# Kernel optimization log

Measured on AMD Instinct MI355X. Metric: run time of the kernel, lower is better.

Reference implementation:

```python
"""Two consecutive layers of a hybrid diffusion / flow-matching backbone over latent tokens,
with the context as an un-noised prefix of the same trunk.

Inputs:
  x      (BATCH, SEQ, D_MODEL)      noisy latent tokens, flattened grid: row = t // GRID_W, col = t % GRID_W
  c      (BATCH, D_MODEL)           per-sample conditioning (timestep embedding + pooled condition)
  ctx    (BATCH, CTX_LEN, D_MODEL)  context tokens (no grid, no position)
  c_ctx  (D_MODEL,)                 learned constant modulation vector for context tokens
  + learned parameters, stacked over layers (all layers / even layers / odd layers)
Output:
  (BATCH, SEQ, D_MODEL) latent residual stream after DEPTH layers.

Even layers: windowed GQA with per-head sink (8 heads) || 2-D neighbourhood attention (8 heads),
             one combined input projection, concatenated heads, one output projection.
Odd layers:  multi-head latent attention (low-rank KV, decoupled 2-D rotary key).
Every layer: adaLN-modulated pre-RMSNorm sub-layers with gated residuals, then a squared-ReLU MLP.
Context tokens use the same weights, are modulated by c_ctx and read only context tokens;
latent queries read their latent selection plus all context keys in one softmax.
"""
import jax
import jax.numpy as jnp
from jax import lax

D_MODEL = 1024
BATCH = 2
SEQ = 8192
DEPTH = 2

GRID_W = 64
CTX_LEN = 256
HEAD_DIM = 64
A_HEADS = 8
A_KV_HEADS = 2
A_WINDOW = 128
A_BLOCK = 128
B_HEADS = 8
NA_ROWS = 8
NA_COLS = 16
QA_W = A_HEADS * HEAD_DIM
KVA_W = A_KV_HEADS * HEAD_DIM
QKVB_W = B_HEADS * HEAD_DIM
EVEN_SPLITS = (QA_W, QA_W + KVA_W, QA_W + 2 * KVA_W, QA_W + 2 * KVA_W + QKVB_W, QA_W + 2 * KVA_W + 2 * QKVB_W)
EVEN_IN = QA_W + 2 * KVA_W + 3 * QKVB_W
EVEN_OUT = (A_HEADS + B_HEADS) * HEAD_DIM
C_HEADS = 16
C_Q_RANK = 384
C_KV_RANK = 256
C_NOPE = 64
C_ROPE = 32
C_V = 64
C_IN = C_Q_RANK + C_KV_RANK + C_ROPE
C_OUT = C_HEADS * C_V
Q_BLOCK = 128
D_FF = 4 * D_MODEL
N_EVEN = (DEPTH + 1) // 2
N_ODD = DEPTH // 2
ROPE_THETA = 10000.0
NORM_EPS = 1e-6
NEG_INF = -1e30


def rms_norm(x, g):
    xf = x.astype(jnp.float32)
    y = xf * lax.rsqrt(jnp.mean(xf * xf, axis=-1, keepdims=True) + NORM_EPS)
    return (y * g.astype(jnp.float32)).astype(x.dtype)


def modulate(h, shift, scale):
    return h * (1 + scale) + shift


def adaln(cond, w, b):
    m = jax.nn.silu(cond) @ w + b
    return jnp.split(m[:, None, :], 6, axis=-1)


def rope_1d(x, pos):
    half = x.shape[-1] // 2
    inv = ROPE_THETA ** (-jnp.arange(half, dtype=jnp.float32) / half)
    ang = pos.astype(jnp.float32)[:, None] * inv[None, :]
    cos, sin = jnp.cos(ang)[:, None, :], jnp.sin(ang)[:, None, :]
    x1, x2 = x[..., :half], x[..., half:]
    return jnp.concatenate([x1 * cos - x2 * sin, x1 * sin + x2 * cos], axis=-1).astype(x.dtype)


def rope_2d(x, row, col):
    half = x.shape[-1] // 2
    return jnp.concatenate([rope_1d(x[..., :half], row), rope_1d(x[..., half:], col)], axis=-1)


def squared_relu_mlp(h, w1, w2):
    return jnp.square(jax.nn.relu(h @ w1)) @ w2


def ctx_self_attention(q, k, v, scale, sink=None):
    bsz, n, hq, dq = q.shape
    g = k.shape[2]
    r = hq // g
    qg = q.reshape(bsz, n, g, r, dq)
    s = jnp.einsum('bqgrd,bkgd->bgrqk', qg, k, preferred_element_type=jnp.float32) * scale
    if sink is not None:
        sk = jnp.broadcast_to(sink.astype(jnp.float32).reshape(g, r)[None, :, :, None, None], (bsz, g, r, n, 1))
        s = jnp.concatenate([s, sk], axis=-1)
    p = jax.nn.softmax(s, axis=-1)[..., :n].astype(v.dtype)
    o = jnp.einsum('bgrqk,bkgd->bqgrd', p, v)
    return o.reshape(bsz, n, hq * v.shape[-1])


def window_attention(q, k, v, kc, vc, sink):
    bsz, seq, hq, d = q.shape
    g = k.shape[2]
    r = hq // g
    nb = seq // A_BLOCK
    qb = q.reshape(bsz, nb, A_BLOCK, g, r, d)

    def band(t):
        tb = jnp.pad(t.reshape(bsz, nb, A_BLOCK, g, d), ((0, 0), (1, 1), (0, 0), (0, 0), (0, 0)))
        return jnp.concatenate([tb[:, :-2], tb[:, 1:-1], tb[:, 2:]], axis=2)

    kb, vb = band(k), band(v)
    qpos = jnp.arange(seq).reshape(nb, A_BLOCK)
    kpos = (jnp.arange(nb)[:, None] - 1) * A_BLOCK + jnp.arange(3 * A_BLOCK)[None, :]
    valid = ((kpos[:, None, :] >= 0) & (kpos[:, None, :] < seq)
             & (jnp.abs(qpos[:, :, None] - kpos[:, None, :]) <= A_WINDOW))
    scale = d ** -0.5
    s_loc = jnp.einsum('bnqgrd,bnkgd->bngrqk', qb, kb, preferred_element_type=jnp.float32) * scale
    s_loc = jnp.where(valid[None, :, None, None], s_loc, NEG_INF)
    s_ctx = jnp.einsum('bnqgrd,bcgd->bngrqc', qb, kc, preferred_element_type=jnp.float32) * scale
    s_sink = jnp.broadcast_to(sink.astype(jnp.float32).reshape(g, r)[None, None, :, :, None, None],
                              (bsz, nb, g, r, A_BLOCK, 1))
    p = jax.nn.softmax(jnp.concatenate([s_loc, s_ctx, s_sink], axis=-1), axis=-1).astype(v.dtype)
    nloc = 3 * A_BLOCK
    nctx = kc.shape[1]
    o = (jnp.einsum('bngrqk,bnkgd->bnqgrd', p[..., :nloc], vb)
         + jnp.einsum('bngrqc,bcgd->bnqgrd', p[..., nloc:nloc + nctx], vc))
    return o.reshape(bsz, seq, hq * d)


def neighbourhood_attention(q, k, v, kc, vc, rpb, rows_n):
    bsz, _, h, d = q.shape
    kh = min(NA_ROWS, rows_n)
    r = jnp.arange(rows_n)
    row_idx = jnp.clip(r - kh // 2, 0, rows_n - kh)[:, None] + jnp.arange(kh)[None, :]
    cq = jnp.arange(GRID_W)
    c0 = jnp.clip(cq - NA_COLS // 2, 0, GRID_W - NA_COLS)
    col_ok = (cq[None, :] >= c0[:, None]) & (cq[None, :] < c0[:, None] + NA_COLS)
    dri = row_idx - r[:, None] + NA_ROWS - 1
    dci = jnp.clip(cq[None, :] - cq[:, None], 1 - NA_COLS, NA_COLS - 1) + NA_COLS - 1
    bias = rpb.astype(jnp.float32)[:, dri[:, None, :, None], dci[None, :, None, :]]
    bias = jnp.moveaxis(bias, 0, 1)
    qg = q.reshape(bsz, rows_n, GRID_W, h, d)
    kg = k.reshape(bsz, rows_n, GRID_W, h, d)[:, row_idx]
    vg = v.reshape(bsz, rows_n, GRID_W, h, d)[:, row_idx]
    scale = d ** -0.5
    s_loc = jnp.einsum('brqhd,brikhd->brhqik', qg, kg, preferred_element_type=jnp.float32) * scale + bias[None]
    s_loc = jnp.where(col_ok[:, None, :], s_loc, NEG_INF).reshape(bsz, rows_n, h, GRID_W, kh * GRID_W)
    s_ctx = jnp.einsum('brqhd,bchd->brhqc', qg, kc, preferred_element_type=jnp.float32) * scale
    p = jax.nn.softmax(jnp.concatenate([s_loc, s_ctx], axis=-1), axis=-1).astype(v.dtype)
    nloc = kh * GRID_W
    p_loc = p[..., :nloc].reshape(bsz, rows_n, h, GRID_W, kh, GRID_W)
    o = jnp.einsum('brhqik,brikhd->brqhd', p_loc, vg) + jnp.einsum('brhqc,bchd->brqhd', p[..., nloc:], vc)
    return o.reshape(bsz, rows_n * GRID_W, h * d)


def blockwise_dense_attention(q, k, v, kc, vc, scale):
    bsz, seq, h, dq = q.shape
    nb = seq // Q_BLOCK
    kall = jnp.concatenate([kc, k], axis=1)
    vall = jnp.concatenate([vc, v], axis=1)
    qb = jnp.moveaxis(q.reshape(bsz, nb, Q_BLOCK, h, dq), 1, 0)

    def one_block(qblk):
        s = jnp.einsum('bqhd,bkhd->bhqk', qblk, kall, preferred_element_type=jnp.float32) * scale
        p = jax.nn.softmax(s, axis=-1).astype(vall.dtype)
        return jnp.einsum('bhqk,bkhd->bqhd', p, vall)

    o = lax.map(one_block, qb)
    return jnp.moveaxis(o, 0, 1).reshape(bsz, seq, h * v.shape[-1])


def even_mixer(h_lat, h_ctx, row, col, rows_n, w_in, w_out, a_qn, a_kn, a_sink, b_qn, b_kn, b_rpb, need_ctx_out):
    def heads(hh):
        bsz, n, _ = hh.shape
        qa, ka, va, qb, kb, vb = jnp.split(hh @ w_in, EVEN_SPLITS, axis=-1)
        qa = rms_norm(qa.reshape(bsz, n, A_HEADS, HEAD_DIM), a_qn)
        ka = rms_norm(ka.reshape(bsz, n, A_KV_HEADS, HEAD_DIM), a_kn)
        va = va.reshape(bsz, n, A_KV_HEADS, HEAD_DIM)
        qb = rms_norm(qb.reshape(bsz, n, B_HEADS, HEAD_DIM), b_qn)
        kb = rms_norm(kb.reshape(bsz, n, B_HEADS, HEAD_DIM), b_kn)
        vb = vb.reshape(bsz, n, B_HEADS, HEAD_DIM)
        return qa, ka, va, qb, kb, vb

    qa, ka, va, qb, kb, vb = heads(h_lat)
    qa_c, ka_c, va_c, qb_c, kb_c, vb_c = heads(h_ctx)
    qa = rope_2d(qa, row, col)
    ka = rope_2d(ka, row, col)
    o_a = window_attention(qa, ka, va, ka_c, va_c, a_sink)
    o_b = neighbourhood_attention(qb, kb, vb, kb_c, vb_c, b_rpb, rows_n)
    y_lat = jnp.concatenate([o_a, o_b], axis=-1) @ w_out
    y_ctx = None
    if need_ctx_out:
        scale = HEAD_DIM ** -0.5
        oa_c = ctx_self_attention(qa_c, ka_c, va_c, scale, a_sink)
        ob_c = ctx_self_attention(qb_c, kb_c, vb_c, scale)
        y_ctx = jnp.concatenate([oa_c, ob_c], axis=-1) @ w_out
    return y_lat, y_ctx


def mla_project(hh, w_in, qa_norm, kva_norm, w_uq, w_ukv, qn_nope, qn_rope, kn_nope, kn_rope):
    bsz, n, _ = hh.shape
    cq, ckv, kr = jnp.split(hh @ w_in, (C_Q_RANK, C_Q_RANK + C_KV_RANK), axis=-1)
    q = (rms_norm(cq, qa_norm) @ w_uq).reshape(bsz, n, C_HEADS, C_NOPE + C_ROPE)
    kv = (rms_norm(ckv, kva_norm) @ w_ukv).reshape(bsz, n, C_HEADS, C_NOPE + C_V)
    q_nope = rms_norm(q[..., :C_NOPE], qn_nope)
    q_rope = rms_norm(q[..., C_NOPE:], qn_rope)
    k_nope = rms_norm(kv[..., :C_NOPE], kn_nope)
    v = kv[..., C_NOPE:]
    k_rope = rms_norm(kr[:, :, None, :], kn_rope)
    return q_nope, q_rope, k_nope, k_rope, v


def odd_mixer(h_lat, h_ctx, row, col, w_in, qa_norm, kva_norm, w_uq, w_ukv,
              qn_nope, qn_rope, kn_nope, kn_rope, w_out, need_ctx_out):
    q_nope, q_rope, k_nope, k_rope, v = mla_project(h_lat, w_in, qa_norm, kva_norm, w_uq, w_ukv,
                                                    qn_nope, qn_rope, kn_nope, kn_rope)
    q = jnp.concatenate([q_nope, rope_2d(q_rope, row, col)], axis=-1)
    k_rope = rope_2d(k_rope, row, col)
    k = jnp.concatenate([k_nope, jnp.broadcast_to(k_rope, k_nope.shape[:-1] + (C_ROPE,))], axis=-1)
    qc_nope, qc_rope, kc_nope, kc_rope, vc = mla_project(h_ctx, w_in, qa_norm, kva_norm, w_uq, w_ukv,
                                                         qn_nope, qn_rope, kn_nope, kn_rope)
    kc = jnp.concatenate([kc_nope, jnp.broadcast_to(kc_rope, kc_nope.shape[:-1] + (C_ROPE,))], axis=-1)
    scale = (C_NOPE + C_ROPE) ** -0.5
    y_lat = blockwise_dense_attention(q, k, v, kc, vc, scale) @ w_out
    y_ctx = None
    if need_ctx_out:
        qc = jnp.concatenate([qc_nope, qc_rope], axis=-1)
        y_ctx = ctx_self_attention(qc, kc, vc, scale) @ w_out
    return y_lat, y_ctx


def setup_inputs(seed: int = 0) -> dict:
    key = jax.random.key(seed)
    ks = jax.random.split(key, 32)
    f32 = jnp.float32

    def nrm(k, shape, fan_in):
        return jax.random.normal(k, shape, f32) * fan_in ** -0.5

    def gain(k, shape):
        return 1.0 + 0.05 * jax.random.normal(k, shape, f32)

    return {
        'x': jax.random.normal(ks[0], (BATCH, SEQ, D_MODEL), f32),
        'c': jax.random.normal(ks[1], (BATCH, D_MODEL), f32),
        'ctx': jax.random.normal(ks[2], (BATCH, CTX_LEN, D_MODEL), f32),
        'c_ctx': jax.random.normal(ks[3], (D_MODEL,), f32),
        'ada_w': nrm(ks[4], (DEPTH, D_MODEL, 6 * D_MODEL), D_MODEL),
        'ada_b': 0.02 * jax.random.normal(ks[5], (DEPTH, 6 * D_MODEL), f32),
        'norm_mix': gain(ks[6], (DEPTH, D_MODEL)),
        'norm_mlp': gain(ks[7], (DEPTH, D_MODEL)),
        'mlp_w1': nrm(ks[8], (DEPTH, D_MODEL, D_FF), D_MODEL),
        'mlp_w2': nrm(ks[9], (DEPTH, D_FF, D_MODEL), D_FF),
        'e_w_in': nrm(ks[10], (N_EVEN, D_MODEL, EVEN_IN), D_MODEL),
        'e_w_out': nrm(ks[11], (N_EVEN, EVEN_OUT, D_MODEL), EVEN_OUT),
        'a_q_norm': gain(ks[12], (N_EVEN, HEAD_DIM)),
        'a_k_norm': gain(ks[13], (N_EVEN, HEAD_DIM)),
        'a_sink': jax.random.normal(ks[14], (N_EVEN, A_HEADS), f32),
        'b_q_norm': gain(ks[15], (N_EVEN, HEAD_DIM)),
        'b_k_norm': gain(ks[16], (N_EVEN, HEAD_DIM)),
        'b_rpb': 0.1 * jax.random.normal(ks[17], (N_EVEN, B_HEADS, 2 * NA_ROWS - 1, 2 * NA_COLS - 1), f32),
        'o_w_in': nrm(ks[18], (N_ODD, D_MODEL, C_IN), D_MODEL),
        'o_qa_norm': gain(ks[19], (N_ODD, C_Q_RANK)),
        'o_kva_norm': gain(ks[20], (N_ODD, C_KV_RANK)),
        'o_w_uq': nrm(ks[21], (N_ODD, C_Q_RANK, C_HEADS * (C_NOPE + C_ROPE)), C_Q_RANK),
        'o_w_ukv': nrm(ks[22], (N_ODD, C_KV_RANK, C_HEADS * (C_NOPE + C_V)), C_KV_RANK),
        'o_qn_nope': gain(ks[23], (N_ODD, C_NOPE)),
        'o_qn_rope': gain(ks[24], (N_ODD, C_ROPE)),
        'o_kn_nope': gain(ks[25], (N_ODD, C_NOPE)),
        'o_kn_rope': gain(ks[26], (N_ODD, C_ROPE)),
        'o_w_out': nrm(ks[27], (N_ODD, C_OUT, D_MODEL), C_OUT),
    }


def reference(x, c, ctx, c_ctx, ada_w, ada_b, norm_mix, norm_mlp, mlp_w1, mlp_w2,
              e_w_in, e_w_out, a_q_norm, a_k_norm, a_sink, b_q_norm, b_k_norm, b_rpb,
              o_w_in, o_qa_norm, o_kva_norm, o_w_uq, o_w_ukv,
              o_qn_nope, o_qn_rope, o_kn_nope, o_kn_rope, o_w_out):
    seq = x.shape[1]
    rows_n = seq // GRID_W
    t = jnp.arange(seq, dtype=jnp.int32)
    row, col = t // GRID_W, t % GRID_W
    for i in range(DEPTH):
        last = i == DEPTH - 1
        j = i // 2
        sh1, sc1, g1, sh2, sc2, g2 = adaln(c, ada_w[i], ada_b[i])
        csh1, csc1, cg1, csh2, csc2, cg2 = adaln(c_ctx[None, :], ada_w[i], ada_b[i])
        h_lat = modulate(rms_norm(x, norm_mix[i]), sh1, sc1)
        h_ctx = modulate(rms_norm(ctx, norm_mix[i]), csh1, csc1)
        if i % 2 == 0:
            y_lat, y_ctx = even_mixer(h_lat, h_ctx, row, col, rows_n, e_w_in[j], e_w_out[j],
                                      a_q_norm[j], a_k_norm[j], a_sink[j],
                                      b_q_norm[j], b_k_norm[j], b_rpb[j], not last)
        else:
            y_lat, y_ctx = odd_mixer(h_lat, h_ctx, row, col, o_w_in[j], o_qa_norm[j], o_kva_norm[j],
                                     o_w_uq[j], o_w_ukv[j], o_qn_nope[j], o_qn_rope[j],
                                     o_kn_nope[j], o_kn_rope[j], o_w_out[j], not last)
        x = x + g1 * y_lat
        x = x + g2 * squared_relu_mlp(modulate(rms_norm(x, norm_mlp[i]), sh2, sc2), mlp_w1[i], mlp_w2[i])
        if not last:
            ctx = ctx + cg1 * y_ctx
            ctx = ctx + cg2 * squared_relu_mlp(modulate(rms_norm(ctx, norm_mlp[i]), csh2, csc2),
                                               mlp_w1[i], mlp_w2[i])
    return x
```

## Files before the change

### kernel.hip

```cpp
#include <hip/hip_runtime.h>
#include <cstdio>
#include <cstdint>
namespace pg8 {
#define PG8_LAS __attribute__((address_space(3)))
typedef unsigned short bf16_t;
typedef short bf16x8 __attribute__((ext_vector_type(8)));
typedef float f32x4 __attribute__((ext_vector_type(4)));
typedef unsigned u32x4 __attribute__((ext_vector_type(4)));
typedef unsigned u32x2 __attribute__((ext_vector_type(2)));
typedef unsigned u32x6 __attribute__((ext_vector_type(6)));
typedef unsigned u32x16 __attribute__((ext_vector_type(16)));
typedef __bf16 bf16x32 __attribute__((ext_vector_type(32)));
constexpr int BM = 256, BK = 64, HALF = 128, HTB = HALF * BK * 2  , STAGE_BYTES = 8 * HTB, NXCD = 8, WGM = 8;

__host__ __device__ __forceinline__ int lds_byte(int r, int c) { const int st = (r >> 4) * 2 + (c >> 5), rr = r & 15, cc = c & 31, ob = rr * 64 + cc * 2; return st * 1024 + (ob ^ (((ob >> 9) & 1) << 5)); }
__host__ __device__ __forceinline__ void stage_rc(int b, int& R, int& C) { const int st = b / 1024, sb = b % 1024, swz = sb ^ (((sb >> 9) & 1) << 5); R = (st >> 1) * 16 + swz / 64; C = (st & 1) * 32 + (swz % 64) / 2; }
__host__ __device__ __forceinline__ int perm32(int rho) { const int n = rho >> 4, i = rho & 15; return 8 * (i >> 2) + 4 * n + (i & 3); }

struct Unit { int pm, pn, kinfo; };
struct Gemm { const bf16_t* A; const bf16_t* Bt; int M, N, K; };

struct StaticOrder {
    int nM, nN, nwg, G, c, ntK;
    int xtiles, xsh;
    __host__ __device__ void init(int M, int N, int K, int G_, int c_, int extra_rows = 0, int S = 1) { nM = M / BM; nN = N / BM; nwg = nM * nN; G = G_; c = c_; ntK = K / BK;
        xtiles = (extra_rows / BM) * nN; xsh = S; }
    __host__ __device__ bool next(int i, Unit& u) const {
        const long L = (long)i * G + c;
        if (L >= nwg) {
            if (xtiles == 0) return false;
            const int nb = (nwg - c + G - 1) / G;
            const int nbc = c < nwg ? nb : 0;
            const long e = (long)(i - nbc) * G + ((c + G - (nwg % G)) % G);
            if (e >= ((long)xtiles << xsh)) return false;
            const int tile = (int)(e >> xsh), ks = (int)e & ((1 << xsh) - 1), xnt = ntK >> xsh;
            u.pm = nM + tile / nN; u.pn = tile % nN; u.kinfo = (ks * xnt) | (xnt << 8) | (1 << 16); return true;
        }
        int wgid = (int)L; { const int q = nwg / NXCD, r = nwg % NXCD, xcd = wgid % NXCD, off = wgid / NXCD; wgid = (xcd < r ? xcd * (q + 1) : r * (q + 1) + (xcd - r) * q) + off; }
        const int nig = WGM * nN, gid = wgid / nig, fm = gid * WGM, gsz = (nM - fm) < WGM ? (nM - fm) : WGM;
        u.pm = fm + ((wgid % nig) % gsz); u.pn = (wgid % nig) / gsz; u.kinfo = ntK << 8; return true;
    }
    __device__ __forceinline__ void a_ready(const Unit&) const {}
    __device__ __forceinline__ void done(const Unit&) const {}
};

__device__ __forceinline__ unsigned cvt_pk_bf16(float lo, float hi) { unsigned r; asm volatile("v_cvt_pk_bf16_f32 %0, %1, %2" : "=v"(r) : "v"(lo), "v"(hi)); return r; }
__device__ __forceinline__ u32x2 pk4bf(f32x4 y) { u32x2 r; r.x = cvt_pk_bf16(y[0], y[1]); r.y = cvt_pk_bf16(y[2], y[3]); return r; }
__device__ __forceinline__ f32x4 unpk4bf(u32x2 w) { f32x4 r; r[0] = __builtin_bit_cast(float, w.x << 16); r[1] = __builtin_bit_cast(float, w.x & 0xffff0000u); r[2] = __builtin_bit_cast(float, w.y << 16); r[3] = __builtin_bit_cast(float, w.y & 0xffff0000u); return r; }
struct EpiAny {
    static constexpr bool AFTER_DRAIN = false;
    int mode; const float* base; void* out; float* ctxres; const float* gate; int ldc, relu2; PG8_LAS unsigned char* scr = nullptr;
    __device__ __forceinline__ bool perm() const { return mode == 1; }
    __device__ __forceinline__ bool headmode() const { return mode == 3; }
    __device__ __forceinline__ static float xsh(float v, int mask, int lane) { return __builtin_bit_cast(float, __builtin_amdgcn_ds_bpermute((lane ^ mask) << 2, __builtin_bit_cast(int, v))); }
    __device__ __forceinline__ void head_epilogue(const f32x4 (&acc)[2][2][4][2], const Unit& u, int wr, int wc, int fr, int fq) const {
        const int H = 4 * u.pn + wc, kind = relu2, lane = fr + 16 * fq;
        const bool f6 = kind != 0 && base[448] != 0.f;
        const bool f6e = kind == 0 && base[449] != 0.f;
        int cls, gsel; float qs = 1.f;
        if (kind == 0) { const float qq = f6e ? 1.6986436f : 0.125f * 1.4426950408889634f, kq = f6e ? 1.6986436f : 1.f;
                         if (H < 8) { cls = 2; gsel = 0; qs = qq; } else if (H < 10) { cls = 2; gsel = 1; qs = kq; } else if (H < 12) { cls = 0; gsel = 0; }
                         else if (H < 20) { cls = 1; gsel = 2; qs = qq; } else if (H < 28) { cls = 1; gsel = 3; qs = kq; } else { cls = 0; gsel = 0; } }
        else if (kind == 1) { qs = f6 ? 1.5349124f : 0.10206207261596575f * 1.4426950408889634f; if (H < 16) { cls = 1; gsel = 4; } else { cls = 3; gsel = 5; } }
        else { if (H < 16) { cls = 1; gsel = 6; if (f6) qs = 1.5349124f; } else { cls = 0; gsel = 0; } }
        const bool lat = u.pm < 64;
        const bool k6e = f6e && (H == 8 || H == 9 || (H >= 20 && H < 28));
        const bool k6 = (f6 && kind == 2 && H < 16) || k6e;
        bf16_t* O = (bf16_t*)out;
        const int col0 = u.pn * BM + 64 * wc + 8 * fq;
        f32x4 gv[2][2];
#pragma unroll
        for (int bj = 0; bj < 2; ++bj)
#pragma unroll
            for (int n = 0; n < 2; ++n) gv[bj][n] = *(const f32x4*)(base + gsel * 64 + 32 * bj + 8 * fq + 4 * n);
#pragma unroll
        for (int ai = 0; ai < 2; ++ai)
#pragma unroll
            for (int m = 0; m < 4; ++m) {
                const int row = u.pm * BM + ai * HALF + wr * 64 + m * 16 + fr;
                f32x4 v[2][2];
#pragma unroll
                for (int bj = 0; bj < 2; ++bj)
#pragma unroll
                    for (int n = 0; n < 2; ++n) v[bj][n] = acc[ai][bj][m][n];
                if (cls != 0) {
                    float s0 = 0.f, s1 = 0.f;
#pragma unroll
                    for (int n = 0; n < 2; ++n)
#pragma unroll
                        for (int e = 0; e < 4; ++e) { s0 += v[0][n][e] * v[0][n][e]; s1 += v[1][n][e] * v[1][n][e]; }
                    if (cls != 3) { s0 += s1; s0 += xsh(s0, 16, lane); s0 += xsh(s0, 32, lane); s0 = s0 * (1.f / 64.f); s1 = s0; }
                    else { s0 += xsh(s0, 16, lane); s0 += xsh(s0, 32, lane); s1 += xsh(s1, 16, lane); s1 += xsh(s1, 32, lane); s0 *= (1.f / 32.f); s1 *= (1.f / 32.f); }
                    const float r0 = 1.f / sqrtf(s0 + 1e-6f), r1 = 1.f / sqrtf(s1 + 1e-6f);
#pragma unroll
                    for (int n = 0; n < 2; ++n) { v[0][n] = v[0][n] * r0 * gv[0][n]; v[1][n] = v[1][n] * r1 * gv[1][n]; }
                    if (lat && cls == 2) {
                        const int t = row & 8191;
                        u32x4 cw[2][2]; const float sgn = fq < 2 ? -1.f : 1.f;
#pragma unroll
                        for (int bj = 0; bj < 2; ++bj) { const int pos = bj == 0 ? (t >> 6) : (t & 63);
#pragma unroll
                            for (int n = 0; n < 2; ++n) cw[bj][n] = *(const u32x4*)((const unsigned*)gate + pos * 16 + 8 * (fq & 1) + 4 * n); }
#pragma unroll
                        for (int bj = 0; bj < 2; ++bj)
#pragma unroll
                            for (int n = 0; n < 2; ++n) { f32x4 p, c, sn;
#pragma unroll
                                for (int e = 0; e < 4; ++e) { p[e] = xsh(v[bj][n][e], 32, lane); c[e] = __builtin_bit_cast(float, cw[bj][n][e] << 16); sn[e] = __builtin_bit_cast(float, cw[bj][n][e] & 0xffff0000u); }
                                v[bj][n] = v[bj][n] * c + (p * sgn) * sn; }
                    }
                    if (lat && cls == 3) {
                        const int t = row & 8191; const int pos = fq < 2 ? (t >> 6) : (t & 63); const float sgn = (fq & 1) ? 1.f : -1.f;
                        u32x4 cw[2];
#pragma unroll
                        for (int n = 0; n < 2; ++n) cw[n] = *(const u32x4*)((const unsigned*)gate + 2048 + pos * 8 + 4 * n);
#pragma unroll
                        for (int bj = 0; bj < 2; ++bj)
#pragma unroll
                            for (int n = 0; n < 2; ++n) { f32x4 p, c, sn;
#pragma unroll
                                for (int e = 0; e < 4; ++e) { p[e] = xsh(v[bj][n][e], 16, lane); c[e] = __builtin_bit_cast(float, cw[n][e] << 16); sn[e] = __builtin_bit_cast(float, cw[n][e] & 0xffff0000u); }
                                v[bj][n] = v[bj][n] * c + (p * sgn) * sn; }
                    }
                    if (qs != 1.f) {
#pragma unroll
                        for (int bj = 0; bj < 2; ++bj)
#pragma unroll
                            for (int n = 0; n < 2; ++n) v[bj][n] = v[bj][n] * qs; }
                }
                if (k6) {
                    PG8_LAS unsigned char* sw = scr + (wr * 4 + wc) * 1024 + fr * 64;
                    unsigned char* img = (unsigned char*)ctxres + (k6e ? ((size_t)(row >> 6) * 10 + (H < 10 ? H - 8 : H - 18)) : ((size_t)(row >> 6) * 16 + H)) * 3072;
                    const int key = row & 63;
#pragma unroll
                    for (int bj = 0; bj < 2; ++bj) {
                        u32x4 w; w.x = cvt_pk_bf16(v[bj][0][0], v[bj][0][1]); w.y = cvt_pk_bf16(v[bj][0][2], v[bj][0][3]); w.z = cvt_pk_bf16(v[bj][1][0], v[bj][1][1]); w.w = cvt_pk_bf16(v[bj][1][2], v[bj][1][3]);
                        *(PG8_LAS u32x4*)(sw + fq * 16) = w;
                        asm volatile("s_waitcnt lgkmcnt(0)" ::: "memory");
                        if (fq == 0) {
                            const u32x4 a0 = *(PG8_LAS u32x4*)(sw), a1 = *(PG8_LAS u32x4*)(sw + 16), a2 = *(PG8_LAS u32x4*)(sw + 32), a3 = *(PG8_LAS u32x4*)(sw + 48);
                            const u32x16 all = {a0.x, a0.y, a0.z, a0.w, a1.x, a1.y, a1.z, a1.w, a2.x, a2.y, a2.z, a2.w, a3.x, a3.y, a3.z, a3.w};
                            const u32x6 c = __builtin_amdgcn_cvt_scalef32_pk32_fp6_bf16(__builtin_bit_cast(bf16x32, all), 1.0f);
                            *(u32x4*)(img + bj * 1024 + key * 16) = (u32x4){c[0], c[1], c[2], c[3]};
                            *(u32x2*)(img + 2048 + bj * 512 + key * 8) = (u32x2){c[4], c[5]};
                        }
                        asm volatile("s_waitcnt lgkmcnt(0)" ::: "memory");
                    }
                    continue;
                }
                bf16_t* rowp = O + (size_t)row * ldc + col0;
#pragma unroll
                for (int bj = 0; bj < 2; ++bj) { u32x4 w; w.x = cvt_pk_bf16(v[bj][0][0], v[bj][0][1]); w.y = cvt_pk_bf16(v[bj][0][2], v[bj][0][3]); w.z = cvt_pk_bf16(v[bj][1][0], v[bj][1][1]); w.w = cvt_pk_bf16(v[bj][1][2], v[bj][1][3]);
                    *(u32x4*)(rowp + 32 * bj) = w; }
            }
    }
    __device__ __forceinline__ void operator()(const f32x4 (&acc)[2][2][4][2], const Unit& u, int wr, int wc, int fr, int fq) const {
        asm volatile("" : "+v"(fr), "+v"(fq));
        if (mode == 1) {
            bf16_t* O = (bf16_t*)out;
            const int row0 = u.pm * BM + wr * 64 + fr, col0 = u.pn * BM + wc * 32 + 8 * fq;
#pragma unroll
            for (int ai = 0; ai < 2; ++ai)
#pragma unroll
                for (int m = 0; m < 4; ++m) { bf16_t* rowp = O + (size_t)(row0 + ai * HALF + m * 16) * ldc + col0;
#pragma unroll
                    for (int bj = 0; bj < 2; ++bj) { f32x4 v0 = acc[ai][bj][m][0], v1 = acc[ai][bj][m][1];
                        if (relu2) {
#pragma unroll
                            for (int e = 0; e < 4; ++e) { float a = fmaxf(v0[e], 0.f), b = fmaxf(v1[e], 0.f); v0[e] = a * a; v1[e] = b * b; } }
                        u32x4 w; w.x = cvt_pk_bf16(v0[0], v0[1]); w.y = cvt_pk_bf16(v0[2], v0[3]); w.z = cvt_pk_bf16(v1[0], v1[1]); w.w = cvt_pk_bf16(v1[2], v1[3]);
                        *(u32x4*)(rowp + bj * HALF) = w; } }
            return;
        }
        if (mode == 3) { head_epilogue(acc, u, wr, wc, fr, fq); return; }
        const int t0 = u.pm * BM; const bool split = (u.kinfo >> 16) != 0; const int cond = t0 < 8192 ? 0 : (t0 < 16384 ? 1 : 2);
        const int col0 = u.pn * BM + wc * 32 + 4 * fq; const float* g = gate + cond * 6144 + col0;
        f32x4 gv[2][2];
#pragma unroll
        for (int bj = 0; bj < 2; ++bj)
#pragma unroll
            for (int n = 0; n < 2; ++n) gv[bj][n] = *(const f32x4*)(g + bj * HALF + n * 16);
        if (split) {
            const int ks = (u.kinfo & 255) / ((u.kinfo >> 8) & 255);
            float* op = ctxres + (size_t)ks * (512 * 1024) + (size_t)(t0 - 16384) * 1024;
#pragma unroll
            for (int ai = 0; ai < 2; ++ai)
#pragma unroll
                for (int m = 0; m < 4; ++m) { const size_t off = (size_t)(wr * 64 + fr + ai * HALF + m * 16) * 1024 + col0;
#pragma unroll
                    for (int bj = 0; bj < 2; ++bj)
#pragma unroll
                        for (int n = 0; n < 2; ++n) *(f32x4*)(op + off + bj * HALF + n * 16) = gv[bj][n] * acc[ai][bj][m][n]; }
            return;
        }
#define PG8_RES_LOOP(LOADB, STOREO) _Pragma("unroll") for (int ai = 0; ai < 2; ++ai) _Pragma("unroll") for (int m = 0; m < 4; ++m) { const size_t off = (size_t)(wr * 64 + fr + ai * HALF + m * 16) * 1024 + col0; \
            _Pragma("unroll") for (int bj = 0; bj < 2; ++bj) _Pragma("unroll") for (int n = 0; n < 2; ++n) { const size_t o2 = off + bj * HALF + n * 16; f32x4 b; LOADB; const f32x4 y = b + gv[bj][n] * acc[ai][bj][m][n]; STOREO; } }
        if (relu2 == 2) { const float* bp = base + (size_t)t0 * 1024; bf16_t* op = (bf16_t*)out + (size_t)t0 * 1024;
            PG8_RES_LOOP(b = *(const f32x4*)(bp + o2), *(u32x2*)(op + o2) = pk4bf(y)); }
        else if (relu2 == 3) { const bf16_t* bp = (const bf16_t*)base + (size_t)t0 * 1024; bf16_t* op = (bf16_t*)out + (size_t)t0 * 1024;
            PG8_RES_LOOP(const u32x2 w = *(const u32x2*)(bp + o2); b = unpk4bf(w), *(u32x2*)(op + o2) = pk4bf(y)); }
        else { const bf16_t* bp = (const bf16_t*)base + (size_t)t0 * 1024; float* op = (float*)out + (size_t)t0 * 1024;
            PG8_RES_LOOP(const u32x2 w = *(const u32x2*)(bp + o2); b = unpk4bf(w), *(f32x4*)(op + o2) = y); }
#undef PG8_RES_LOOP
    }
};

template <class Epi, class Sched, bool ALIGN_EPI = false, bool SP2 = false>
__device__ __forceinline__ void gemm_phase(PG8_LAS unsigned char* lds, const Gemm g, const Sched& S, const Epi& E, const int tid) {
    const int wid = __builtin_amdgcn_readfirstlane(tid >> 6), lane = tid & 63, wr = wid >> 2, wc = wid & 3, fr = lane & 15, fq = lane >> 4;
    const int K = g.K;
    unsigned voffA[2], voffB[2];
#pragma unroll
    for (int i = 0; i < 2; ++i) { int R, C; stage_rc(tid * 16 + i * 8192, R, C); const int Rb = E.headmode() ? (64 * (R >> 5) + perm32(R & 31)) : (E.perm() ? ((R & ~31) + perm32(R & 31)) : R);
        voffA[i] = (unsigned)(R * K + C) * 2u; voffB[i] = (unsigned)(Rb * K + C) * 2u; }
    const size_t kstep = (size_t)(BK * 2);
    const size_t hstep = (size_t)HALF * K * 2;
    const size_t tstep = 2 * hstep;
    const size_t hstepB = E.headmode() ? (size_t)32 * K * 2 : hstep;
    const unsigned ldsw = (unsigned)wid * 1024u;
    const int aoff = lds_byte(wr * 64 + fr, fq * 8), boff = lds_byte(wc * 32 + fr, fq * 8);
#define PG8_SA(b, h) (((b) * 2 + (h)) * HTB)
#define PG8_SB(b, h) ((4 + (b) * 2 + (h)) * HTB)
#define PG8_STAGE(bufoff, gbase, voff) do { _Pragma("unroll") for (int _i = 0; _i < 2; ++_i) \
        __builtin_amdgcn_global_load_lds((const unsigned*)((const char*)(gbase) + (voff)[_i]), (PG8_LAS unsigned*)(lds + (bufoff) + ldsw + _i * 8192), 16, 0, 0); } while (0)
#define PG8_LDA(dst, b, h) do { _Pragma("unroll") for (int m = 0; m < 4; ++m) _Pragma("unroll") for (int k = 0; k < 2; ++k) dst[m][k] = *(const PG8_LAS bf16x8*)(lds + PG8_SA(b, h) + aoff + m * 2048 + k * 1024); } while (0)
#define PG8_LDB(dst, b, h) do { _Pragma("unroll") for (int n = 0; n < 2; ++n) _Pragma("unroll") for (int k = 0; k < 2; ++k) dst[n][k] = *(const PG8_LAS bf16x8*)(lds + PG8_SB(b, h) + boff + n * 2048 + k * 1024); } while (0)
#define PG8_MMA(ai, bj, At, Bt) do { __builtin_amdgcn_s_setprio(1); _Pragma("unroll") for (int m = 0; m < 4; ++m) _Pragma("unroll") for (int n = 0; n < 2; ++n) _Pragma("unroll") for (int k = 0; k < 2; ++k) \
        acc[ai][bj][m][n] = __builtin_amdgcn_mfma_f32_16x16x32_bf16(Bt[n][k], At[m][k], acc[ai][bj][m][n], 0, 0, 0); __builtin_amdgcn_s_setprio(0); } while (0)
#define PG8_WAIT_V(n) asm volatile("s_waitcnt vmcnt(" #n ")" ::: "memory")
#define PG8_WAIT_L(n) asm volatile("s_waitcnt lgkmcnt(" #n ")" ::: "memory")
#define PG8_BAR __builtin_amdgcn_s_barrier()
#define PG8_SCHED __builtin_amdgcn_sched_barrier(0)
    Unit cur, nxt; int ui = 0;
    if (!S.next(0, cur)) return;
    f32x4 acc[2][2][4][2];
#pragma unroll
    for (int a = 0; a < 2; ++a)
#pragma unroll
        for (int b = 0; b < 2; ++b)
#pragma unroll
            for (int m = 0; m < 4; ++m)
#pragma unroll
                for (int n = 0; n < 2; ++n) acc[a][b][m][n] = (f32x4){0.f, 0.f, 0.f, 0.f};
    bf16x8 At[4][2], B0[2][2], B1[2][2];
    const char* cA = (const char*)g.A + (size_t)cur.pm * tstep + (size_t)(cur.kinfo & 255) * (BK * 2); const char* cB = (const char*)g.Bt + (size_t)cur.pn * tstep + (size_t)(cur.kinfo & 255) * (BK * 2);
    S.a_ready(cur);
    if constexpr (SP2) {
        PG8_STAGE(PG8_SB(0, 0), cB, voffB); PG8_STAGE(PG8_SB(0, 1), cB + hstepB, voffB); PG8_STAGE(PG8_SA(0, 0), cA, voffA); PG8_STAGE(PG8_SA(0, 1), cA + hstep, voffA);
        if (wr == 1) PG8_BAR;
        PG8_WAIT_V(2); PG8_BAR;
        PG8_STAGE(PG8_SB(1, 0), cB + kstep, voffB); PG8_STAGE(PG8_SA(1, 0), cA + kstep, voffA); PG8_STAGE(PG8_SB(1, 1), cB + hstepB + kstep, voffB);
        PG8_WAIT_V(6); PG8_BAR;
    } else {
        PG8_STAGE(PG8_SB(0, 0), cB, voffB); PG8_STAGE(PG8_SA(0, 0), cA, voffA); PG8_STAGE(PG8_SB(0, 1), cB + hstepB, voffB); PG8_STAGE(PG8_SA(0, 1), cA + hstep, voffA);
        if (wr == 1) PG8_BAR;
        PG8_WAIT_V(4); PG8_BAR;
        PG8_STAGE(PG8_SB(1, 0), cB + kstep, voffB); PG8_STAGE(PG8_SA(1, 0), cA + kstep, voffA); PG8_STAGE(PG8_SB(1, 1), cB + hstepB + kstep, voffB);
        PG8_WAIT_V(6); PG8_BAR;
    }
    for (;;) {
        const bool has_next = S.next(ui + 1, nxt);
        const char* nA = has_next ? (const char*)g.A + (size_t)nxt.pm * tstep + (size_t)(nxt.kinfo & 255) * (BK * 2) : cA; const char* nB = has_next ? (const char*)g.Bt + (size_t)nxt.pn * tstep + (size_t)(nxt.kinfo & 255) * (BK * 2) : cB;
        const int nt = (cur.kinfo >> 8) & 255;
        for (int t = 0; t < nt; t += 2) {
            const bool last = (t == nt - 2);
            const char* a1 = cA + (size_t)(t + 1) * kstep;
            const char* a2 = last ? nA : cA + (size_t)(t + 2) * kstep; const char* b2 = last ? nB : cB + (size_t)(t + 2) * kstep;
            const char* a3 = a2 + kstep; const char* b3 = b2 + kstep;
            if (last && has_next) S.a_ready(nxt);
            if constexpr (SP2) {
            PG8_LDB(B0, 0, 0); PG8_LDB(B1, 0, 1); PG8_SCHED; PG8_LDA(At, 0, 0); PG8_STAGE(PG8_SA(1, 1), a1 + hstep, voffA);
            PG8_WAIT_V(8); PG8_WAIT_L(0); PG8_BAR; PG8_MMA(0, 0, At, B0); PG8_MMA(0, 1, At, B1); PG8_BAR; PG8_SCHED;
            PG8_LDA(At, 0, 1); PG8_STAGE(PG8_SB(0, 0), b2, voffB); PG8_STAGE(PG8_SB(0, 1), b2 + hstepB, voffB); PG8_STAGE(PG8_SA(0, 0), a2, voffA);
            PG8_WAIT_V(8); PG8_WAIT_L(0); PG8_BAR; PG8_MMA(1, 0, At, B0); PG8_MMA(1, 1, At, B1); PG8_BAR; PG8_SCHED;
            PG8_LDB(B0, 1, 0); PG8_LDB(B1, 1, 1); PG8_SCHED; PG8_LDA(At, 1, 0); PG8_STAGE(PG8_SA(0, 1), a2 + hstep, voffA);
            PG8_WAIT_V(8); PG8_WAIT_L(0); PG8_BAR; PG8_MMA(0, 0, At, B0); PG8_MMA(0, 1, At, B1); PG8_BAR; PG8_SCHED;
            PG8_LDA(At, 1, 1); PG8_STAGE(PG8_SB(1, 0), b3, voffB); PG8_STAGE(PG8_SB(1, 1), b3 + hstepB, voffB); PG8_STAGE(PG8_SA(1, 0), a3, voffA);
            PG8_WAIT_V(8); PG8_WAIT_L(0); PG8_BAR; PG8_MMA(1, 0, At, B0); PG8_MMA(1, 1, At, B1); PG8_BAR; PG8_SCHED;
            } else {
            PG8_LDB(B0, 0, 0); PG8_SCHED; PG8_LDA(At, 0, 0); PG8_STAGE(PG8_SA(1, 1), a1 + hstep, voffA);
            PG8_WAIT_L(8); PG8_BAR; PG8_WAIT_L(0); PG8_MMA(0, 0, At, B0); PG8_BAR; PG8_SCHED;
            PG8_LDB(B1, 0, 1); PG8_STAGE(PG8_SB(0, 0), b2, voffB);
            PG8_BAR; PG8_WAIT_L(0); PG8_MMA(0, 1, At, B1); PG8_BAR;
            PG8_LDA(At, 0, 1); PG8_STAGE(PG8_SA(0, 0), a2, voffA);
            PG8_BAR; PG8_WAIT_L(0); PG8_MMA(1, 0, At, B0); PG8_BAR; PG8_SCHED;
            PG8_STAGE(PG8_SB(0, 1), b2 + hstepB, voffB);
            PG8_WAIT_V(6); PG8_BAR; PG8_MMA(1, 1, At, B1); PG8_BAR;
            PG8_LDB(B0, 1, 0); PG8_SCHED; PG8_LDA(At, 1, 0); PG8_STAGE(PG8_SA(0, 1), a2 + hstep, voffA);
            PG8_WAIT_L(8); PG8_BAR; PG8_WAIT_L(0); PG8_MMA(0, 0, At, B0); PG8_BAR; PG8_SCHED;
            PG8_LDB(B1, 1, 1); PG8_STAGE(PG8_SB(1, 0), b3, voffB);
            PG8_BAR; PG8_WAIT_L(0); PG8_MMA(0, 1, At, B1); PG8_BAR;
            PG8_LDA(At, 1, 1); PG8_STAGE(PG8_SA(1, 0), a3, voffA);
            PG8_BAR; PG8_WAIT_L(0); PG8_MMA(1, 0, At, B0); PG8_BAR; PG8_SCHED;
            PG8_STAGE(PG8_SB(1, 1), b3 + hstepB, voffB);
            PG8_WAIT_V(6); PG8_BAR; PG8_MMA(1, 1, At, B1); PG8_BAR;
            }
        }
        if constexpr (ALIGN_EPI) { if (wr == 0) PG8_BAR; }
        if constexpr (!Epi::AFTER_DRAIN) { E(acc, cur, wr, wc, fr, fq); S.done(cur); }
        if (!has_next) break;
#pragma unroll
        for (int a = 0; a < 2; ++a)
#pragma unroll
            for (int b = 0; b < 2; ++b)
#pragma unroll
                for (int m = 0; m < 4; ++m)
#pragma unroll
                    for (int n = 0; n < 2; ++n) acc[a][b][m][n] = (f32x4){0.f, 0.f, 0.f, 0.f};
        cur = nxt; cA = nA; cB = nB; ++ui;
        if constexpr (ALIGN_EPI) { if (wr == 1) PG8_BAR; }
    }
    PG8_WAIT_V(0);
    if constexpr (!ALIGN_EPI) { if (wr == 0) PG8_BAR; }
    PG8_BAR;
    if constexpr (Epi::AFTER_DRAIN) { E.fused(acc, cur, wr, wc, fr, fq, lds, wid, lane); S.done(cur); }
#undef PG8_SA
#undef PG8_SB
#undef PG8_STAGE
#undef PG8_LDA
#undef PG8_LDB
#undef PG8_MMA
#undef PG8_WAIT_V
#undef PG8_WAIT_L
#undef PG8_BAR
#undef PG8_SCHED
}
}
namespace att {
#define ATT_LAS __attribute__((address_space(3)))
typedef unsigned short bf16;
typedef short bf16x8 __attribute__((ext_vector_type(8)));
typedef short s16x4 __attribute__((ext_vector_type(4)));
typedef float f32x16 __attribute__((ext_vector_type(16)));
typedef unsigned u32x4 __attribute__((ext_vector_type(4)));
typedef ATT_LAS char lchar;
constexpr int KBUF = 12288, VBUF = 16384;
constexpr int L_K = 0, L_V = 2 * KBUF, L_WS = L_V + 2 * VBUF, L_RPB = L_WS + 2048, L_END = L_RPB + 2048;
constexpr float LOG2E = 1.4426950408889634f;
#define ATT_SBAR() __builtin_amdgcn_sched_barrier(0)
__device__ __forceinline__ int crow(int r, int hi) { return (r & 3) + 8 * (r >> 2) + 4 * hi; }
__device__ __forceinline__ unsigned cvtpk(float lo, float hi) { unsigned r; asm volatile("v_cvt_pk_bf16_f32 %0, %1, %2" : "=v"(r) : "v"(lo), "v"(hi)); return r; }
__device__ __forceinline__ int v_st(int k, int c) { const int kk = (k & ~0xC) | ((k & 4) << 1) | ((k & 8) >> 1); return ((kk >> 3) * 4 + (c >> 5)) * 512 + ((kk & 7) * 32 + (c & 31)) * 2; }
__device__ __forceinline__ int v_rd_base(int lane) { return ((lane & 3) << 3) | (((lane >> 2) & 3) << 6) | (((lane >> 4) & 1) << 5) | (((lane >> 5) & 1) << 8); }
constexpr int v_rd_off(int d0, int ks, int half) { return d0 * 512 + ks * 4096 + half * 2048; }
template <int OFF> __device__ __forceinline__ s16x4 tr_read(unsigned vb) {
  s16x4 r; asm volatile("ds_read_b64_tr_b16 %0, %1 offset:%2" : "=&v"(r) : "v"(vb), "i"(OFF) : "memory"); return r;
}
template <int D0> __device__ __forceinline__ void pv_one(f32x16& od, unsigned vb, bf16x8 pa0, bf16x8 pa1, bf16x8 pa2, bf16x8 pa3) {
  const s16x4 l0 = tr_read<v_rd_off(D0, 0, 0)>(vb), h0 = tr_read<v_rd_off(D0, 0, 1)>(vb), l1 = tr_read<v_rd_off(D0, 1, 0)>(vb), h1 = tr_read<v_rd_off(D0, 1, 1)>(vb);
  const s16x4 l2 = tr_read<v_rd_off(D0, 2, 0)>(vb), h2 = tr_read<v_rd_off(D0, 2, 1)>(vb), l3 = tr_read<v_rd_off(D0, 3, 0)>(vb), h3 = tr_read<v_rd_off(D0, 3, 1)>(vb);
  asm volatile("s_waitcnt lgkmcnt(0)" ::: "memory"); ATT_SBAR();
#define ATT_PK(L, H) (bf16x8){L[0], L[1], L[2], L[3], H[0], H[1], H[2], H[3]}
  od = __builtin_amdgcn_mfma_f32_32x32x16_bf16(pa0, ATT_PK(l0, h0), od, 0, 0, 0);
  od = __builtin_amdgcn_mfma_f32_32x32x16_bf16(pa1, ATT_PK(l1, h1), od, 0, 0, 0);
  od = __builtin_amdgcn_mfma_f32_32x32x16_bf16(pa2, ATT_PK(l2, h2), od, 0, 0, 0);
  od = __builtin_amdgcn_mfma_f32_32x32x16_bf16(pa3, ATT_PK(l3, h3), od, 0, 0, 0);
#undef ATT_PK
}

template <int DKC, class U>
__device__ __forceinline__ void unit(const U& u, lchar* lds, int tid) {
  asm volatile("" : "+v"(tid));
  const int lane = tid & 63, r32 = lane & 31, hi = lane >> 5;
  const int wid = __builtin_amdgcn_readfirstlane(tid >> 6);
  lchar* Kl = lds + L_K; lchar* Vl = lds + L_V;
  ATT_LAS float* ws = (ATT_LAS float*)(lds + L_WS) + wid * 64;
  bf16x8 qr[DKC / 2];
#pragma unroll
  for (int d0 = 0; d0 < DKC / 2; ++d0) qr[d0] = *(const bf16x8*)u.qptr(wid, r32, d0, hi);
  const int vrow = tid >> 3, vch = tid & 7, vst = v_st(vrow, vch * 8);
  const int krow0 = tid & 63, kch0 = tid >> 6;
  const bool k2 = (DKC > 8) && (tid < 64 * (DKC - 8));
  const unsigned vb0 = (unsigned)(uintptr_t)Vl + (unsigned)v_rd_base(lane);
  bf16x8 kst0, kst1 = {}, vstr;
  const int NT = u.nt();
#define ATT_SLOAD(t) do { const long R_ = u.krow(t); kst0 = *(const bf16x8*)u.kptr(R_ + krow0, kch0); if (k2) kst1 = *(const bf16x8*)u.kptr(R_ + krow0, 8 + kch0); \
    vstr = *(const bf16x8*)u.vptr(R_ + vrow, vch); } while (0)
#define ATT_SWRITE(b) do { *(ATT_LAS bf16x8*)(Kl + (b) * KBUF + kch0 * 1024 + krow0 * 16) = kst0; if (k2) *(ATT_LAS bf16x8*)(Kl + (b) * KBUF + (8 + kch0) * 1024 + krow0 * 16) = kst1; \
    *(ATT_LAS bf16x8*)(Vl + (b) * VBUF + vst) = vstr; } while (0)
  float m_reg = -1e30f, l_reg = 0.f; f32x16 o[2]; o[0] = f32x16{}; o[1] = f32x16{};
  ATT_SLOAD(0); ATT_SWRITE(0); __syncthreads();
  for (int t = 0; t < NT; ++t) {
    const int buf = t & 1;
    if (t + 1 < NT) ATT_SLOAD(t + 1);
    if (!u.skip(t, wid)) {
      f32x16 p0 = f32x16{}, p1 = f32x16{};
      { const lchar* kb = Kl + buf * KBUF + hi * 1024 + r32 * 16;
#pragma unroll
        for (int d0 = 0; d0 < DKC / 2; ++d0) {
          const bf16x8 b0 = *(const ATT_LAS bf16x8*)(kb + d0 * 2048);
          const bf16x8 b1 = *(const ATT_LAS bf16x8*)(kb + d0 * 2048 + 512);
          p0 = __builtin_amdgcn_mfma_f32_32x32x16_bf16(b0, qr[d0], p0, 0, 0, 0);
          p1 = __builtin_amdgcn_mfma_f32_32x32x16_bf16(b1, qr[d0], p1, 0, 0, 0); } }
      u.mask(p0, p1, t, wid, r32, hi);
      float pmax = p0[0];
#pragma unroll
      for (int r = 1; r < 16; ++r) pmax = fmaxf(pmax, p0[r]);
#pragma unroll
      for (int r = 0; r < 16; ++r) pmax = fmaxf(pmax, p1[r]);
      { auto rr = __builtin_amdgcn_permlane32_swap(__float_as_uint(pmax), __float_as_uint(pmax), false, false);
        pmax = fmaxf(__uint_as_float(rr[0]), __uint_as_float(rr[1])); }
      const float mn = fmaxf(m_reg, pmax);
      const float alpha = __builtin_amdgcn_exp2f(m_reg - mn);
      m_reg = mn;
#pragma unroll
      for (int r = 0; r < 16; ++r) { p0[r] = __builtin_amdgcn_exp2f(p0[r] - mn); p1[r] = __builtin_amdgcn_exp2f(p1[r] - mn); }
      float ps = 0.f;
#pragma unroll
      for (int r = 0; r < 16; ++r) ps += p0[r];
#pragma unroll
      for (int r = 0; r < 16; ++r) ps += p1[r];
      { auto rr = __builtin_amdgcn_permlane32_swap(__float_as_uint(ps), __float_as_uint(ps), false, false);
        ps = __uint_as_float(rr[0]) + __uint_as_float(rr[1]); }
      l_reg = l_reg * alpha + ps;
      if (__any(alpha < 1.f)) {
        if (hi == 0) ws[r32] = alpha;
        asm volatile("s_waitcnt lgkmcnt(0)" ::: "memory");
#pragma unroll
        for (int r = 0; r < 16; ++r) { const float a = ws[crow(r, hi)]; o[0][r] *= a; o[1][r] *= a; }
      }
      bf16x8 pa0, pa1, pa2, pa3;
#define ATT_PK4(P, BASE, OUT) do { unsigned a0 = cvtpk(P[BASE + 0], P[BASE + 1]), a1 = cvtpk(P[BASE + 2], P[BASE + 3]);   \
    unsigned b0 = cvtpk(P[BASE + 4], P[BASE + 5]), b1 = cvtpk(P[BASE + 6], P[BASE + 7]);                              \
    auto r0 = __builtin_amdgcn_permlane32_swap(a0, b0, false, false); auto r1 = __builtin_amdgcn_permlane32_swap(a1, b1, false, false); \
    u32x4 w = {r0[0], r1[0], r0[1], r1[1]}; OUT = __builtin_bit_cast(bf16x8, w); } while (0)
      ATT_PK4(p0, 0, pa0); ATT_PK4(p0, 8, pa1); ATT_PK4(p1, 0, pa2); ATT_PK4(p1, 8, pa3);
#undef ATT_PK4
      const unsigned vb = vb0 + (unsigned)(buf * VBUF);
      pv_one<0>(o[0], vb, pa0, pa1, pa2, pa3); pv_one<1>(o[1], vb, pa0, pa1, pa2, pa3);
    }
    if (t + 1 < NT) ATT_SWRITE(buf ^ 1);
    __syncthreads();
  }
#undef ATT_SLOAD
#undef ATT_SWRITE
  { const float sk = u.sink(wid); l_reg += __builtin_amdgcn_exp2f(sk - m_reg); }
  if (hi == 0) ws[r32] = l_reg;
  asm volatile("s_waitcnt lgkmcnt(0)" ::: "memory");
  float rli[16];
#pragma unroll
  for (int r = 0; r < 16; ++r) rli[r] = __builtin_amdgcn_rcpf(ws[crow(r, hi)]);
#pragma unroll
  for (int r = 0; r < 16; ++r) { bf16* op = u.orow(wid, crow(r, hi));
    op[r32] = (bf16)(cvtpk(o[0][r] * rli[r], 0.f) & 0xffffu); op[32 + r32] = (bf16)(cvtpk(o[1][r] * rli[r], 0.f) & 0xffffu); }
  asm volatile("s_waitcnt lgkmcnt(0)" ::: "memory");
}

constexpr int ROWS_LAT = 16384;
struct UWin {
  const bf16* QKV; bf16* O; const float* sinkp; int b, n, g, hh; int i0, cnt;
  __device__ __forceinline__ void init() { i0 = (n == 0) ? 2 : 0; cnt = (n == 0 || n == 63) ? 4 : 6; }
  __device__ __forceinline__ int nt() const { return 4 + cnt; }
  __device__ __forceinline__ int kpos0(int t) const { return 128 * (n - 1) + 64 * (i0 + t - 4); }
  __device__ __forceinline__ long krow(int t) const { return t < 4 ? (long)(ROWS_LAT + 256 * b + 64 * t) : (long)(8192 * b + kpos0(t)); }
  __device__ __forceinline__ const bf16* kptr(long row, int ch) const { return QKV + row * 2304 + 512 + 64 * g + ch * 8; }
  __device__ __forceinline__ const bf16* vptr(long row, int ch) const { return QKV + row * 2304 + 640 + 64 * g + ch * 8; }
  __device__ __forceinline__ int head(int wid) const { return 4 * g + 2 * hh + (wid >> 2); }
  __device__ __forceinline__ int qpos0(int wid) const { return 128 * n + 32 * (wid & 3); }
  __device__ __forceinline__ const bf16* qptr(int wid, int r32, int d0, int hi) const { return QKV + (long)(8192 * b + qpos0(wid) + r32) * 2304 + 64 * head(wid) + 16 * d0 + 8 * hi; }
  __device__ __forceinline__ bool skip(int t, int wid) const { if (t < 4) return false; const int k0 = kpos0(t), q0 = qpos0(wid); return (k0 + 63 < q0 - 128) || (k0 > q0 + 31 + 128); }
  __device__ __forceinline__ void mask(f32x16& p0, f32x16& p1, int t, int wid, int r32, int hi) const {
    if (t < 4) return;
    const int dq = kpos0(t) - (qpos0(wid) + r32);
#pragma unroll
    for (int r = 0; r < 16; ++r) { const int d = dq + crow(r, hi); if (d > 128 || d < -128) p0[r] = -INFINITY; if (d + 32 > 128 || d + 32 < -128) p1[r] = -INFINITY; }
  }
  __device__ __forceinline__ float sink(int wid) const { return sinkp[head(wid)] * LOG2E; }
  __device__ __forceinline__ bf16* orow(int wid, int row) const { return O + (long)(8192 * b + qpos0(wid) + row) * 1024 + 64 * head(wid); }
};
struct UNa {
  const bf16* QKV; bf16* O; const ATT_LAS float* rpbl; int b, h, R4; int krlo, nloc;
  __device__ __forceinline__ static int clampi(int v, int lo, int hi_) { return v < lo ? lo : (v > hi_ ? hi_ : v); }
  __device__ __forceinline__ void init() { krlo = clampi(4 * R4 - 4, 0, 120); const int krhi = clampi(4 * R4 - 1, 0, 120) + 7; nloc = krhi - krlo + 1; }
  __device__ __forceinline__ int nt() const { return 4 + nloc; }
  __device__ __forceinline__ long krow(int t) const { return t < 4 ? (long)(ROWS_LAT + 256 * b + 64 * t) : (long)(8192 * b + 64 * (krlo + t - 4)); }
  __device__ __forceinline__ const bf16* kptr(long row, int ch) const { return QKV + row * 2304 + 1280 + 64 * h + ch * 8; }
  __device__ __forceinline__ const bf16* vptr(long row, int ch) const { return QKV + row * 2304 + 1792 + 64 * h + ch * 8; }
  __device__ __forceinline__ int qrow(int wid) const { return 4 * R4 + (wid >> 1); }
  __device__ __forceinline__ const bf16* qptr(int wid, int r32, int d0, int hi) const { return QKV + (long)(8192 * b + 64 * qrow(wid) + 32 * (wid & 1) + r32) * 2304 + 768 + 64 * h + 16 * d0 + 8 * hi; }
  __device__ __forceinline__ bool skip(int t, int wid) const { if (t < 4) return false; const int kr = krlo + t - 4, w0 = clampi(qrow(wid) - 4, 0, 120); return kr < w0 || kr > w0 + 7; }
  __device__ __forceinline__ void mask(f32x16& p0, f32x16& p1, int t, int wid, int r32, int hi) const {
    if (t < 4) return;
    const int kr = krlo + t - 4, qc = 32 * (wid & 1) + r32, c0 = clampi(qc - 8, 0, 48);
    const ATT_LAS float* brow = rpbl + (kr - qrow(wid) + 7) * 31 + 15;
#pragma unroll
    for (int r = 0; r < 16; ++r) {
      { const int kc = crow(r, hi); const bool ok = kc >= c0 && kc < c0 + 16; const float bv = brow[clampi(kc - qc, -15, 15)]; p0[r] = ok ? p0[r] + bv : -INFINITY; }
      { const int kc = 32 + crow(r, hi); const bool ok = kc >= c0 && kc < c0 + 16; const float bv = brow[clampi(kc - qc, -15, 15)]; p1[r] = ok ? p1[r] + bv : -INFINITY; } }
  }
  __device__ __forceinline__ float sink(int) const { return -INFINITY; }
  __device__ __forceinline__ bf16* orow(int wid, int row) const { return O + (long)(8192 * b + 64 * qrow(wid) + 32 * (wid & 1) + row) * 1024 + 512 + 64 * h; }
};
struct UCtx {
  const bf16* QKV; bf16* O; const float* sinkp; int b, hx; int qcol, kcol, vcol, ocol;
  __device__ __forceinline__ void init() { if (hx < 8) { qcol = 64 * hx; kcol = 512 + 64 * (hx >> 2); vcol = 640 + 64 * (hx >> 2); ocol = 64 * hx; }
    else { const int h = hx - 8; qcol = 768 + 64 * h; kcol = 1280 + 64 * h; vcol = 1792 + 64 * h; ocol = 512 + 64 * h; } }
  __device__ __forceinline__ int nt() const { return 4; }
  __device__ __forceinline__ long krow(int t) const { return (long)(ROWS_LAT + 256 * b + 64 * t); }
  __device__ __forceinline__ const bf16* kptr(long row, int ch) const { return QKV + row * 2304 + kcol + ch * 8; }
  __device__ __forceinline__ const bf16* vptr(long row, int ch) const { return QKV + row * 2304 + vcol + ch * 8; }
  __device__ __forceinline__ const bf16* qptr(int wid, int r32, int d0, int hi) const { return QKV + (long)(ROWS_LAT + 256 * b + 32 * wid + r32) * 2304 + qcol + 16 * d0 + 8 * hi; }
  __device__ __forceinline__ bool skip(int, int) const { return false; }
  __device__ __forceinline__ void mask(f32x16&, f32x16&, int, int, int, int) const {}
  __device__ __forceinline__ float sink(int) const { return hx < 8 ? sinkp[hx] * LOG2E : -INFINITY; }
  __device__ __forceinline__ bf16* orow(int wid, int row) const { return O + (long)(ROWS_LAT + 256 * b + 32 * wid + row) * 1024 + ocol; }
};
struct UDense {
  const bf16* Q; const bf16* KV; const bf16* KR; bf16* O; int b, h, qb;
  __device__ __forceinline__ int nt() const { return 132; }
  __device__ __forceinline__ long krow(int t) const { return t < 4 ? (long)(ROWS_LAT + 256 * b + 64 * t) : (long)(8192 * b + 64 * (t - 4)); }
  __device__ __forceinline__ const bf16* kptr(long row, int ch) const { return ch < 8 ? KV + row * 2048 + 64 * h + ch * 8 : KR + row * 32 + (ch - 8) * 8; }
  __device__ __forceinline__ const bf16* vptr(long row, int ch) const { return KV + row * 2048 + 1024 + 64 * h + ch * 8; }
  __device__ __forceinline__ const bf16* qptr(int wid, int r32, int d0, int hi) const { const bf16* qp = Q + (long)(8192 * b + 256 * qb + 32 * wid + r32) * 1536;
    return d0 < 4 ? qp + 64 * h + 16 * d0 + 8 * hi : qp + 1024 + 32 * h + 16 * (d0 - 4) + 8 * hi; }
  __device__ __forceinline__ bool skip(int, int) const { return false; }
  __device__ __forceinline__ void mask(f32x16&, f32x16&, int, int, int, int) const {}
  __device__ __forceinline__ float sink(int) const { return -INFINITY; }
  __device__ __forceinline__ bf16* orow(int wid, int row) const { return O + (long)(8192 * b + 256 * qb + 32 * wid + row) * 1024 + 64 * h; }
};
#undef ATT_SBAR
}
namespace attd {
typedef unsigned short bf16;
using bf16x8 = __attribute__((ext_vector_type(8))) short;
using s16x4 = __attribute__((ext_vector_type(4))) short;
using f32x16 = __attribute__((ext_vector_type(16))) float;
using u32x4 = __attribute__((ext_vector_type(4))) unsigned;
using i32x2 = __attribute__((ext_vector_type(2))) int;
using i32x4 = __attribute__((ext_vector_type(4))) int;
using i32x8 = __attribute__((ext_vector_type(8))) int;
using u32x6 = __attribute__((ext_vector_type(6))) unsigned;
using u32x16 = __attribute__((ext_vector_type(16))) unsigned;
typedef __bf16 bf16x32 __attribute__((ext_vector_type(32)));
constexpr int NW = 8, NT = 132, KSLOT = 5120, VSLOT = 8192;
constexpr int LDS_K = 0, LDS_V = 3 * KSLOT, LDS_WS = LDS_V + 3 * VSLOT, LDS_OST = LDS_WS + NW * 64 * 4, LDS_BYTES = LDS_OST + NW * 4096;
__device__ __forceinline__ int crow(int r, int hi) { return (r & 3) + 8 * (r >> 2) + 4 * hi; }
#define AF_SBAR() __builtin_amdgcn_sched_barrier(0)
__device__ __forceinline__ void glds16(unsigned voff, const void* sbase, unsigned lds_dst) { unsigned keep;
  asm volatile("s_mov_b32 %0, m0\n\ts_mov_b32 m0, %3\n\ts_nop 0\n\tglobal_load_lds_dwordx4 %1, %2\n\ts_mov_b32 m0, %0" : "=&s"(keep) : "v"(voff), "s"(sbase), "s"(lds_dst) : "memory"); }
typedef float f32x2_t __attribute__((ext_vector_type(2))); typedef __bf16 bf16x2_t __attribute__((ext_vector_type(2)));
__device__ __forceinline__ unsigned cvtpk_s(float lo, float hi) { f32x2_t v = {lo, hi}; bf16x2_t b = __builtin_convertvector(v, bf16x2_t); return __builtin_bit_cast(unsigned, b); }
#define AF_WAIT_BAR(N) asm volatile("s_waitcnt vmcnt(" #N ") lgkmcnt(0)\n\ts_barrier" ::: "memory")
typedef __attribute__((address_space(3))) const char* lds_cptr;
typedef short v4i16_t __attribute__((ext_vector_type(4)));
__device__ __forceinline__ i32x8 ld6(lds_cptr p16, lds_cptr p8) { const i32x4 a = *(const __attribute__((address_space(3))) i32x4*)p16; const i32x2 b = *(const __attribute__((address_space(3))) i32x2*)p8;
  return (i32x8){a.x, a.y, a.z, a.w, b.x, b.y, 0, 0}; }
__device__ __forceinline__ s16x4 vtr(lds_cptr p) { return __builtin_bit_cast(s16x4, __builtin_amdgcn_ds_read_tr16_b64_v4i16((__attribute__((address_space(3))) v4i16_t*)p)); }
__device__ __forceinline__ long tile_row(int b, int t) { return t < 4 ? (long)(16384 + 256 * b + 64 * t) : (long)(8192 * b + 64 * (t - 4)); }
__device__ __forceinline__ u32x6 to_fp6(u32x4 a0, u32x4 a1, u32x4 a2, u32x4 a3) { const u32x16 all = {a0.x, a0.y, a0.z, a0.w, a1.x, a1.y, a1.z, a1.w, a2.x, a2.y, a2.z, a2.w, a3.x, a3.y, a3.z, a3.w};
  return __builtin_amdgcn_cvt_scalef32_pk32_fp6_bf16(__builtin_bit_cast(bf16x32, all), 1.0f); }

__device__ __forceinline__ void dense_unit(int b, int h, int qb, const bf16* Q, const bf16* __restrict__ KV, const char* __restrict__ K6N, const char* __restrict__ K6R, bf16* O, char* shm, const int tid) {
  const int lane = tid & 63, r32 = lane & 31, hi = lane >> 5; const int wid = __builtin_amdgcn_readfirstlane(tid >> 6);
  const unsigned lds0 = (unsigned)(uintptr_t)shm;
  float* wsf = (float*)(shm + LDS_WS) + wid * 64;
  const bool wnp = wid < 3 || wid >= 5; const int pc = wnp ? (wid < 3 ? wid : wid - 5) : wid - 3;
  const unsigned voffK = (unsigned)(lane * 16);
  const char* sK = wnp ? K6N + h * 3072 + pc * 1024 : K6R + pc * 1024; const long kts = wnp ? 16 * 3072 : 2048;
  const unsigned voffV = (unsigned)((16 * (wid & 3) + (lane >> 2)) * 2048 + (wid >> 2) * 32 + (lane & 3) * 8) * 2u;
  const char* sV = (const char*)(KV + 1024 + 64 * h);
  const unsigned kdst = lds0 + LDS_K + (wnp ? pc * 1024 : 3072 + pc * 1024), vdst = lds0 + LDS_V + wid * 1024;
#define AF_DMA_K(t, ks) do { const long G_ = tile_row(b, (t)) >> 6; glds16(voffK, sK + G_ * kts, (unsigned)__builtin_amdgcn_readfirstlane(kdst + (ks))); } while (0)
#define AF_DMA_V(t, vs) do { const long R_ = tile_row(b, (t)); glds16(voffV, sV + R_ * 4096, (unsigned)__builtin_amdgcn_readfirstlane(vdst + (vs))); } while (0)
  const lds_cptr shm3 = (lds_cptr)shm;
  const lds_cptr kp16 = shm3 + LDS_K + hi * 1024 + r32 * 16;
  const lds_cptr kp8 = shm3 + LDS_K + 2048 + hi * 512 + r32 * 8;
  const lds_cptr vp0 = shm3 + LDS_V + ((lane >> 4) & 1) * 32 + (lane & 3) * 8 + (4 * hi + ((lane & 15) >> 2)) * 64;
  AF_DMA_K(0, 0); AF_DMA_V(0, 0); AF_DMA_K(1, KSLOT); AF_DMA_K(2, 2 * KSLOT);
  i32x8 qn, qr;
  { const bf16* qp = Q + (long)(8192 * b + 256 * qb + 32 * wid + r32) * 1536; const bf16* qa = qp + 64 * h + 32 * hi; const bf16* qc = qp + 1024 + 32 * h;
    const u32x6 n6 = to_fp6(*reinterpret_cast<const u32x4*>(qa), *reinterpret_cast<const u32x4*>(qa + 8), *reinterpret_cast<const u32x4*>(qa + 16), *reinterpret_cast<const u32x4*>(qa + 24));
    u32x6 r6 = to_fp6(*reinterpret_cast<const u32x4*>(qc), *reinterpret_cast<const u32x4*>(qc + 8), *reinterpret_cast<const u32x4*>(qc + 16), *reinterpret_cast<const u32x4*>(qc + 24));
    if (hi) r6 = (u32x6){0u, 0u, 0u, 0u, 0u, 0u};
    qn = (i32x8){(int)n6[0], (int)n6[1], (int)n6[2], (int)n6[3], (int)n6[4], (int)n6[5], 0, 0}; qr = (i32x8){(int)r6[0], (int)r6[1], (int)r6[2], (int)r6[3], (int)r6[4], (int)r6[5], 0, 0}; }
  float l_reg = 0.f; f32x16 o[2]; o[0] = f32x16{}; o[1] = f32x16{};
  f32x16 pA0, pA1, pB0, pB1; i32x8 kn0, kn1, kr0, kr1;
  int s_prev = 0, s_cur = 0, s_next = 1;
#define AF_ROT() do { s_prev = s_cur; s_cur = s_next; s_next = (s_next == 2) ? 0 : s_next + 1; } while (0)
#define AF_MF(a, b, c) __builtin_amdgcn_mfma_f32_32x32x16_bf16(a, b, c, 0, 0, 0)
#define AF_MX(a, b, c) __builtin_amdgcn_mfma_scale_f32_32x32x64_f8f6f4(a, b, c, 2, 2, 0, 0x7b7b7b7b, 0, 0x7f7f7f7f)
#define AF_EX(v) __builtin_amdgcn_exp2f(v)
  const f32x16 zero16 = f32x16{};
  AF_WAIT_BAR(0);
  { pA0 = AF_MX(ld6(kp16, kp8), qn, zero16); pA1 = AF_MX(ld6(kp16 + 512, kp8 + 256), qn, zero16);
    pA0 = AF_MX(ld6(kp16 + 3072, kp8 + 2048), qr, pA0); pA1 = AF_MX(ld6(kp16 + 3072 + 512, kp8 + 2048 + 256), qr, pA1);
#pragma unroll
    for (int r = 0; r < 16; ++r) { pA0[r] = AF_EX(pA0[r]); pA1[r] = AF_EX(pA1[r]); } }
  AF_WAIT_BAR(0);
  AF_DMA_K(3, 0); AF_DMA_V(1, VSLOT);
  AF_ROT();
  { const lds_cptr k16_ = kp16 + s_cur * KSLOT, k8_ = kp8 + s_cur * KSLOT; kn0 = ld6(k16_, k8_); kn1 = ld6(k16_ + 512, k8_ + 256); kr0 = ld6(k16_ + 3072, k8_ + 2048); kr1 = ld6(k16_ + 3072 + 512, k8_ + 2048 + 256); }
  AF_WAIT_BAR(2);
  s16x4 vlo[8], vhi[8]; u32x4 pw0, pw1, pw2, pw3;
#define AF_PKW(P, B) cvtpk_s(P[B], P[B + 1])
#define AF_PAF(k) __builtin_bit_cast(bf16x8, pw##k)
#define AF_VFR(i) (bf16x8){vlo[i][0], vlo[i][1], vlo[i][2], vlo[i][3], vhi[i][0], vhi[i][1], vhi[i][2], vhi[i][3]}
#define AF_PIN(x) asm volatile("" : "+v"(x))
#define AF_VRD(i) do { vlo[i] = vtr(vp_ + (((i) >> 2) * 4096 + ((i) & 3) * 1024)); vhi[i] = vtr(vp_ + (((i) >> 2) * 4096 + ((i) & 3) * 1024 + 512)); AF_SBAR(); } while (0)
#define AF_GB(MF, X, B) do { MF; X[B] = AF_EX(X[B]); X[B + 1] = AF_EX(X[B + 1]); X[B + 2] = AF_EX(X[B + 2]); X[B + 3] = AF_EX(X[B + 3]); AF_PIN(X); AF_SBAR(); } while (0)
#define AF_KRD(G, j) do { if (G) { const lds_cptr k16_ = kp16 + s_next * KSLOT, k8_ = kp8 + s_next * KSLOT; \
      if ((j) == 0) kn0 = ld6(k16_, k8_); if ((j) == 1) kn1 = ld6(k16_ + 512, k8_ + 256); \
      if ((j) == 2) kr0 = ld6(k16_ + 3072, k8_ + 2048); if ((j) == 3) kr1 = ld6(k16_ + 3072 + 512, k8_ + 2048 + 256); AF_SBAR(); } } while (0)
#define AF_A4(P, B) do { sacc += P[B]; sacc += P[B + 1]; sacc += P[B + 2]; sacc += P[B + 3]; } while (0)
#define AF_STEP(C0, C1, P0, P1, t, GK, GV, GL) do { AF_SBAR(); \
    const lds_cptr vp_ = vp0 + s_prev * VSLOT; \
    float sacc = (P0[0] + P0[1]); \
    AF_VRD(0); AF_VRD(4); \
    { C0 = AF_MX(kn0, qn, zero16); sacc += P0[2]; sacc += P0[3]; AF_A4(P0, 4); AF_PIN(sacc); \
      pw0[0] = AF_PKW(P0, 0); pw0[1] = AF_PKW(P0, 2); pw0[2] = AF_PKW(P0, 4); pw0[3] = AF_PKW(P0, 6); AF_PIN(pw0); AF_SBAR(); } \
    AF_VRD(1); AF_VRD(5); \
    { C1 = AF_MX(kn1, qn, zero16); AF_A4(P0, 8); AF_A4(P0, 12); AF_PIN(sacc); \
      pw1[0] = AF_PKW(P0, 8); pw1[1] = AF_PKW(P0, 10); pw1[2] = AF_PKW(P0, 12); pw1[3] = AF_PKW(P0, 14); AF_PIN(pw1); AF_SBAR(); } \
    AF_VRD(2); AF_VRD(6); \
    { C0 = AF_MX(kr0, qr, C0); AF_A4(P1, 0); AF_A4(P1, 4); AF_PIN(sacc); \
      pw2[0] = AF_PKW(P1, 0); pw2[1] = AF_PKW(P1, 2); pw2[2] = AF_PKW(P1, 4); pw2[3] = AF_PKW(P1, 6); AF_PIN(pw2); AF_SBAR(); } \
    if (GK) { AF_DMA_K((t) + 3, s_cur * KSLOT); AF_SBAR(); } \
    AF_VRD(3); AF_VRD(7); \
    { C1 = AF_MX(kr1, qr, C1); AF_A4(P1, 8); AF_A4(P1, 12); AF_PIN(sacc); \
      pw3[0] = AF_PKW(P1, 8); pw3[1] = AF_PKW(P1, 10); pw3[2] = AF_PKW(P1, 12); pw3[3] = AF_PKW(P1, 14); AF_PIN(pw3); AF_SBAR(); } \
    if (GV) { AF_DMA_V((t) + 1, s_next * VSLOT); AF_SBAR(); } \
    l_reg += sacc; \
    AF_SBAR(); \
    AF_GB(o[0] = AF_MF(AF_PAF(0), AF_VFR(0), o[0]), C0, 0);  AF_KRD(GL, 0); \
    AF_GB(o[1] = AF_MF(AF_PAF(0), AF_VFR(4), o[1]), C0, 4);  AF_KRD(GL, 1); \
    AF_GB(o[0] = AF_MF(AF_PAF(1), AF_VFR(1), o[0]), C0, 8);  AF_KRD(GL, 2); \
    AF_GB(o[1] = AF_MF(AF_PAF(1), AF_VFR(5), o[1]), C0, 12); AF_KRD(GL, 3); \
    AF_GB(o[0] = AF_MF(AF_PAF(2), AF_VFR(2), o[0]), C1, 0); \
    AF_GB(o[1] = AF_MF(AF_PAF(2), AF_VFR(6), o[1]), C1, 4); \
    AF_GB(o[0] = AF_MF(AF_PAF(3), AF_VFR(3), o[0]), C1, 8); \
    AF_GB(o[1] = AF_MF(AF_PAF(3), AF_VFR(7), o[1]), C1, 12); \
  } while (0)
  int t = 1;
  for (; t + 3 < NT; t += 2) {
    AF_STEP(pB0, pB1, pA0, pA1, t, true, true, true);     AF_WAIT_BAR(2); AF_ROT();
    AF_STEP(pA0, pA1, pB0, pB1, t + 1, true, true, true); AF_WAIT_BAR(2); AF_ROT();
  }
  AF_STEP(pB0, pB1, pA0, pA1, NT - 3, false, true, true);  AF_WAIT_BAR(1); AF_ROT();
  AF_STEP(pA0, pA1, pB0, pB1, NT - 2, false, true, true);  AF_WAIT_BAR(0); AF_ROT();
  AF_STEP(pB0, pB1, pA0, pA1, NT - 1, false, false, false);
  { float sacc = pB0[0] + pB0[1];
#pragma unroll
    for (int r = 2; r < 16; ++r) sacc += pB0[r];
#pragma unroll
    for (int r = 0; r < 16; ++r) sacc += pB1[r];
    l_reg += sacc;
    pw0 = (u32x4){AF_PKW(pB0, 0), AF_PKW(pB0, 2), AF_PKW(pB0, 4), AF_PKW(pB0, 6)}; pw1 = (u32x4){AF_PKW(pB0, 8), AF_PKW(pB0, 10), AF_PKW(pB0, 12), AF_PKW(pB0, 14)};
    pw2 = (u32x4){AF_PKW(pB1, 0), AF_PKW(pB1, 2), AF_PKW(pB1, 4), AF_PKW(pB1, 6)}; pw3 = (u32x4){AF_PKW(pB1, 8), AF_PKW(pB1, 10), AF_PKW(pB1, 12), AF_PKW(pB1, 14)};
    AF_SBAR();
    const lds_cptr vp_ = vp0 + s_cur * VSLOT;
#pragma unroll
    for (int i = 0; i < 8; ++i) { vlo[i] = vtr(vp_ + ((i >> 2) * 4096 + (i & 3) * 1024)); vhi[i] = vtr(vp_ + ((i >> 2) * 4096 + (i & 3) * 1024 + 512)); }
    o[0] = AF_MF(AF_PAF(0), AF_VFR(0), o[0]); o[1] = AF_MF(AF_PAF(0), AF_VFR(4), o[1]);
    o[0] = AF_MF(AF_PAF(1), AF_VFR(1), o[0]); o[1] = AF_MF(AF_PAF(1), AF_VFR(5), o[1]);
    o[0] = AF_MF(AF_PAF(2), AF_VFR(2), o[0]); o[1] = AF_MF(AF_PAF(2), AF_VFR(6), o[1]);
    o[0] = AF_MF(AF_PAF(3), AF_VFR(3), o[0]); o[1] = AF_MF(AF_PAF(3), AF_VFR(7), o[1]); }
  { auto rr = __builtin_amdgcn_permlane32_swap(__float_as_uint(l_reg), __float_as_uint(l_reg), false, false); l_reg = __uint_as_float(rr[0]) + __uint_as_float(rr[1]); }
  if (hi == 0) wsf[32 + r32] = l_reg; asm volatile("s_waitcnt lgkmcnt(0)" ::: "memory");
  float rli[16];
#pragma unroll
  for (int r = 0; r < 16; ++r) rli[r] = __builtin_amdgcn_rcpf(wsf[32 + crow(r, hi)]);
  bf16* Ow = O + (long)(8192 * b + 256 * qb + 32 * wid) * 1024 + 64 * h;
  { bf16* stg = (bf16*)(shm + LDS_OST) + wid * 2048;
#pragma unroll
    for (int r = 0; r < 16; ++r) { const int orow = crow(r, hi);
#pragma unroll
      for (int d0 = 0; d0 < 2; ++d0) stg[orow * 64 + d0 * 32 + r32] = (bf16)(cvtpk_s(o[d0][r] * rli[r], 0.f) & 0xffffu); }
    asm volatile("s_waitcnt lgkmcnt(0)" ::: "memory");
#pragma unroll
    for (int i = 0; i < 4; ++i) { const int row = i * 8 + (lane >> 3), ch = lane & 7; const u32x4 v = *(const u32x4*)(stg + row * 64 + ch * 8); *(u32x4*)(Ow + (long)row * 1024 + ch * 8) = v; } }
  asm volatile("s_waitcnt vmcnt(0) lgkmcnt(0)\n\ts_barrier" ::: "memory");
#undef AF_DMA_K
#undef AF_DMA_V
#undef AF_ROT
#undef AF_PKW
#undef AF_PAF
#undef AF_VFR
#undef AF_PIN
#undef AF_MF
#undef AF_MX
#undef AF_EX
#undef AF_VRD
#undef AF_GB
#undef AF_KRD
#undef AF_A4
#undef AF_STEP
}
#undef AF_SBAR
#undef AF_WAIT_BAR
}
namespace attf {
typedef unsigned short bf16;
using bf16x8 = __attribute__((ext_vector_type(8))) short;
using s16x4 = __attribute__((ext_vector_type(4))) short;
using f32x16 = __attribute__((ext_vector_type(16))) float;
using u32x4 = __attribute__((ext_vector_type(4))) unsigned;
using i32x2 = __attribute__((ext_vector_type(2))) int;
using i32x4 = __attribute__((ext_vector_type(4))) int;
using i32x8 = __attribute__((ext_vector_type(8))) int;
using u32x6 = __attribute__((ext_vector_type(6))) unsigned;
using u32x16 = __attribute__((ext_vector_type(16))) unsigned;
typedef __bf16 bf16x32 __attribute__((ext_vector_type(32)));
constexpr int NW = 8, KSLOT = 12288, VSLOT = 8192;
constexpr int LDS_K = 0, LDS_V = 3 * KSLOT, LDS_WS = LDS_V + 3 * VSLOT, LDS_OST = LDS_WS + NW * 64 * 4, LDS_RPB = LDS_OST + NW * 4096, LDS_BYTES = LDS_RPB + 2048;
__device__ __forceinline__ int crow(int r, int hi) { return (r & 3) + 8 * (r >> 2) + 4 * hi; }
#define AF_SBAR() __builtin_amdgcn_sched_barrier(0)
__device__ __forceinline__ void glds16(unsigned voff, const void* sbase, unsigned lds_dst) { unsigned keep;
  asm volatile("s_mov_b32 %0, m0\n\ts_mov_b32 m0, %3\n\ts_nop 0\n\tglobal_load_lds_dwordx4 %1, %2\n\ts_mov_b32 m0, %0" : "=&s"(keep) : "v"(voff), "s"(sbase), "s"(lds_dst) : "memory"); }
typedef float f32x2_t __attribute__((ext_vector_type(2))); typedef __bf16 bf16x2_t __attribute__((ext_vector_type(2)));
__device__ __forceinline__ unsigned cvtpk_s(float lo, float hi) { f32x2_t v = {lo, hi}; bf16x2_t b = __builtin_convertvector(v, bf16x2_t); return __builtin_bit_cast(unsigned, b); }
#define AF_WAIT_BAR(N) asm volatile("s_waitcnt vmcnt(" #N ") lgkmcnt(0)\n\ts_barrier" ::: "memory")
typedef __attribute__((address_space(3))) const char* lds_cptr;
typedef short v4i16_t __attribute__((ext_vector_type(4)));
__device__ __forceinline__ void kload2(bf16x8* kf, lds_cptr kp, int j) { kf[2 * j] = *(const __attribute__((address_space(3))) bf16x8*)(kp + j * 2048); kf[2 * j + 1] = *(const __attribute__((address_space(3))) bf16x8*)(kp + j * 2048 + 512); }
__device__ __forceinline__ i32x8 ld6(lds_cptr p16, lds_cptr p8) { const i32x4 a = *(const __attribute__((address_space(3))) i32x4*)p16; const i32x2 b = *(const __attribute__((address_space(3))) i32x2*)p8;
  const i32x4 b4 = __builtin_shufflevector(b, b, 0, 1, -1, -1); return __builtin_shufflevector(a, b4, 0, 1, 2, 3, 4, 5, -1, -1); }
__device__ __forceinline__ i32x8 to_fp6(u32x4 a0, u32x4 a1, u32x4 a2, u32x4 a3) { const u32x16 all = {a0.x, a0.y, a0.z, a0.w, a1.x, a1.y, a1.z, a1.w, a2.x, a2.y, a2.z, a2.w, a3.x, a3.y, a3.z, a3.w};
  const u32x6 c = __builtin_amdgcn_cvt_scalef32_pk32_fp6_bf16(__builtin_bit_cast(bf16x32, all), 1.0f); return __builtin_bit_cast(i32x8, __builtin_shufflevector(c, c, 0, 1, 2, 3, 4, 5, -1, -1)); }
__device__ __forceinline__ s16x4 vtr(lds_cptr p) { return __builtin_bit_cast(s16x4, __builtin_amdgcn_ds_read_tr16_b64_v4i16((__attribute__((address_space(3))) v4i16_t*)p)); }

template <int DKC, class U, bool F6 = false>
__device__ __forceinline__ void fast_unit(const U& u, char* shm, int tid) {
  static_assert(DKC == 8 || DKC == 12, "q/k dim 64 or 96"); static_assert(!F6 || DKC == 8, "fp6 logits: q/k dim 64");
  asm volatile("" : "+v"(tid));
  constexpr int ND0 = DKC / 2;
  const int lane = tid & 63, r32 = lane & 31, hi = lane >> 5; const int wid = __builtin_amdgcn_readfirstlane(tid >> 6);
  const unsigned lds0 = (unsigned)(uintptr_t)shm;
  float* wsf = (float*)(shm + LDS_WS) + wid * 64;
  const int NT = u.nt();
  const unsigned voffKA = (unsigned)(lane * u.kpitch + 8 * wid) * 2u;
  const unsigned voffKB = (unsigned)(lane * 32 + 8 * (wid & 3)) * 2u;
  const unsigned voffV = (unsigned)((16 * (wid & 3) + (lane >> 2)) * u.vpitch + (wid >> 2) * 32 + (lane & 3) * 8) * 2u;
  const unsigned kdstA = lds0 + LDS_K + wid * 1024, kdstB = lds0 + LDS_K + (8 + (wid & 3)) * 1024, vdst = lds0 + LDS_V + wid * 1024;
  const int pc6 = wid % 3; const unsigned voffK6 = (unsigned)(lane * 16), kdst6 = lds0 + LDS_K + pc6 * 1024;
#define AF_DMA_KA(t, ks) do { const long R_ = u.trow(t); if constexpr (F6) glds16(voffK6, u.k6base + (R_ >> 6) * 30720 + pc6 * 1024, (unsigned)__builtin_amdgcn_readfirstlane(kdst6 + (ks))); \
    else glds16(voffKA, (const char*)u.kbase + R_ * (2 * u.kpitch), (unsigned)__builtin_amdgcn_readfirstlane(kdstA + (ks))); } while (0)
#define AF_DMA_KB(t, ks) do { if constexpr (DKC == 12) { const long R_ = u.trow(t); glds16(voffKB, (const char*)u.krbase + R_ * 64, (unsigned)__builtin_amdgcn_readfirstlane(kdstB + (ks))); } } while (0)
#define AF_DMA_K(t, ks) do { AF_DMA_KA(t, ks); AF_DMA_KB(t, ks); } while (0)
#define AF_DMA_V(t, vs) do { const long R_ = u.trow(t); glds16(voffV, (const char*)u.vbase + R_ * (2 * u.vpitch), (unsigned)__builtin_amdgcn_readfirstlane(vdst + (vs))); } while (0)
#define AF_WAITN(NSTEPS_K, NV) do { if constexpr (DKC == 12) { if ((NSTEPS_K) == 2 && (NV) == 1) AF_WAIT_BAR(5); else if ((NSTEPS_K) == 1 && (NV) == 1) AF_WAIT_BAR(3); else if ((NV) == 1) AF_WAIT_BAR(1); else AF_WAIT_BAR(0); } \
    else { if ((NSTEPS_K) == 2 && (NV) == 1) AF_WAIT_BAR(3); else if ((NSTEPS_K) == 1 && (NV) == 1) AF_WAIT_BAR(2); else if ((NV) == 1) AF_WAIT_BAR(1); else AF_WAIT_BAR(0); } } while (0)
  const lds_cptr shm3 = (lds_cptr)shm; const lds_cptr kp0 = shm3 + LDS_K + hi * 1024 + r32 * 16;
  const lds_cptr kp8 = shm3 + LDS_K + 2048 + hi * 512 + r32 * 8;
  const lds_cptr vp0 = shm3 + LDS_V + ((lane >> 4) & 1) * 32 + (lane & 3) * 8 + (4 * hi + ((lane & 15) >> 2)) * 64;
  bf16x8 qr[ND0]; i32x8 qn;
  if constexpr (F6) { const bf16* qa = u.qptr(wid, r32, 0, 0) + 32 * hi;
    qn = to_fp6(*reinterpret_cast<const u32x4*>(qa), *reinterpret_cast<const u32x4*>(qa + 8), *reinterpret_cast<const u32x4*>(qa + 16), *reinterpret_cast<const u32x4*>(qa + 24)); }
  else {
#pragma unroll
    for (int d0 = 0; d0 < ND0; ++d0) qr[d0] = *reinterpret_cast<const bf16x8*>(u.qptr(wid, r32, d0, hi)); }
  AF_DMA_K(0, 0); AF_DMA_V(0, 0); AF_DMA_K(1, KSLOT); AF_DMA_K(2, 2 * KSLOT);
  float l_reg = 0.f; f32x16 o[2]; o[0] = f32x16{}; o[1] = f32x16{};
  f32x16 pA0, pA1, pB0, pB1; bf16x8 kf[DKC]; i32x8 kn0, kn1;
#define AF_MX6(a, b, c) __builtin_amdgcn_mfma_scale_f32_32x32x64_f8f6f4(a, b, c, 2, 2, 0, 0x7b7b7b7b, 0, 0x7f7f7f7f)
  int s_prev = 0, s_cur = 0, s_next = 1;
#define AF_ROT() do { s_prev = s_cur; s_cur = s_next; s_next = (s_next == 2) ? 0 : s_next + 1; } while (0)
  AF_WAITN(2, 1);
  { const char* kb = shm + LDS_K + hi * 1024 + r32 * 16; pA0 = f32x16{}; pA1 = f32x16{};
    if constexpr (F6) { pA0 = AF_MX6(ld6(kp0, kp8), qn, pA0); pA1 = AF_MX6(ld6(kp0 + 512, kp8 + 256), qn, pA1); }
    else
#pragma unroll
    for (int d0 = 0; d0 < ND0; ++d0) { const bf16x8 b0 = *reinterpret_cast<const bf16x8*>(kb + d0 * 2048), b1 = *reinterpret_cast<const bf16x8*>(kb + d0 * 2048 + 512);
      pA0 = __builtin_amdgcn_mfma_f32_32x32x16_bf16(b0, qr[d0], pA0, 0, 0, 0); pA1 = __builtin_amdgcn_mfma_f32_32x32x16_bf16(b1, qr[d0], pA1, 0, 0, 0); }
    if constexpr (U::HAS_MASK) u.mask(pA0, pA1, 0, wid, r32, hi);
#pragma unroll
    for (int r = 0; r < 16; ++r) { pA0[r] = __builtin_amdgcn_exp2f(pA0[r]); pA1[r] = __builtin_amdgcn_exp2f(pA1[r]); } }
  AF_WAIT_BAR(0);
  AF_DMA_K(3, 0); AF_DMA_V(1, VSLOT);
  AF_ROT();
  if constexpr (F6) { kn0 = ld6(kp0 + s_cur * KSLOT, kp8 + s_cur * KSLOT); kn1 = ld6(kp0 + s_cur * KSLOT + 512, kp8 + s_cur * KSLOT + 256); }
  else {
#pragma unroll
    for (int j = 0; j < ND0; ++j) kload2(kf, kp0 + s_cur * KSLOT, j); }
  AF_WAITN(1, 1);
  s16x4 vlo[8], vhi[8]; u32x4 pw0, pw1, pw2, pw3;
#define AF_PKW(P, B) cvtpk_s(P[B], P[B + 1])
#define AF_PAF(k) __builtin_bit_cast(bf16x8, pw##k)
#define AF_VFR(i) (bf16x8){vlo[i][0], vlo[i][1], vlo[i][2], vlo[i][3], vhi[i][0], vhi[i][1], vhi[i][2], vhi[i][3]}
#define AF_PIN(x) asm volatile("" : "+v"(x))
#define AF_MF(a, b, c) __builtin_amdgcn_mfma_f32_32x32x16_bf16(a, b, c, 0, 0, 0)
#define AF_EX(v) __builtin_amdgcn_exp2f(v)
#define AF_VRD(i) do { vlo[i] = vtr(vp_ + (((i) >> 2) * 4096 + ((i) & 3) * 1024)); vhi[i] = vtr(vp_ + (((i) >> 2) * 4096 + ((i) & 3) * 1024 + 512)); AF_SBAR(); } while (0)
#define AF_GA4(MF, A0, A1, A2, A3, W0, W1, PW) do { MF; sacc += A0; sacc += A1; sacc += A2; sacc += A3; AF_PIN(sacc); W0; W1; AF_PIN(PW); AF_SBAR(); } while (0)
#define AF_GA3(MF, A0, A1, A2, W0, W1, PW) do { MF; sacc += A0; sacc += A1; sacc += A2; AF_PIN(sacc); W0; W1; AF_PIN(PW); AF_SBAR(); } while (0)
#define AF_GA2(MF, A0, A1, W0, PW) do { MF; sacc += A0; sacc += A1; AF_PIN(sacc); W0; AF_PIN(PW); AF_SBAR(); } while (0)
#define AF_GB(MF, X, B) do { MF; X[B] = AF_EX(X[B]); X[B + 1] = AF_EX(X[B + 1]); X[B + 2] = AF_EX(X[B + 2]); X[B + 3] = AF_EX(X[B + 3]); AF_PIN(X); AF_SBAR(); } while (0)
#define AF_KRD(G, j) do { if constexpr (F6) { if ((j) < 2) { if (G) { if ((j) == 0) kn0 = ld6(kp0 + s_next * KSLOT, kp8 + s_next * KSLOT); else kn1 = ld6(kp0 + s_next * KSLOT + 512, kp8 + s_next * KSLOT + 256); AF_SBAR(); } } } \
    else if ((j) < ND0) { if (G) { kload2(kf, kp0 + s_next * KSLOT, (j) < ND0 ? (j) : 0); AF_SBAR(); } } } while (0)
  const f32x16 zero16 = f32x16{};
#define AF_PHASE_A12(C0, C1, P0, P1, t, GK, GV) do { \
    AF_VRD(0); float sacc = (P0[0] + P0[1]); \
    AF_GA3(C0 = AF_MF(kf[0], qr[0], zero16), P0[2], P0[3], P0[4],     pw0[0] = AF_PKW(P0, 0), pw0[1] = AF_PKW(P0, 2), pw0); \
    AF_VRD(4); AF_GA3(C1 = AF_MF(kf[1], qr[0], zero16), P0[5], P0[6], P0[7],     pw0[2] = AF_PKW(P0, 4), pw0[3] = AF_PKW(P0, 6), pw0); \
    AF_VRD(1); AF_GA3(C0 = AF_MF(kf[2], qr[1], C0),     P0[8], P0[9], P0[10],    pw1[0] = AF_PKW(P0, 8), pw1[1] = AF_PKW(P0, 10), pw1); \
    AF_VRD(5); AF_GA3(C1 = AF_MF(kf[3], qr[1], C1),     P0[11], P0[12], P0[13],  pw1[2] = AF_PKW(P0, 12), pw1[3] = AF_PKW(P0, 14), pw1); \
    AF_VRD(2); AF_GA3(C0 = AF_MF(kf[4], qr[2], C0),     P0[14], P0[15], P1[0],   pw2[0] = AF_PKW(P1, 0), pw2[1] = AF_PKW(P1, 2), pw2); \
    AF_VRD(6); AF_GA3(C1 = AF_MF(kf[5], qr[2], C1),     P1[1], P1[2], P1[3],     pw2[2] = AF_PKW(P1, 4), pw2[3] = AF_PKW(P1, 6), pw2); \
    AF_VRD(3); AF_GA2(C0 = AF_MF(kf[6], qr[3], C0),     P1[4], P1[5],            pw3[0] = AF_PKW(P1, 8), pw3); \
    AF_VRD(7); AF_GA2(C1 = AF_MF(kf[7], qr[3], C1),     P1[6], P1[7],            pw3[1] = AF_PKW(P1, 10), pw3); \
    AF_GA2(C0 = AF_MF(kf[8 % DKC], qr[4 % ND0], C0),    P1[8], P1[9],            pw3[2] = AF_PKW(P1, 12), pw3); \
    if (GK) { AF_DMA_KA((t) + 3, s_cur * KSLOT); AF_SBAR(); } \
    AF_GA2(C1 = AF_MF(kf[9 % DKC], qr[4 % ND0], C1),    P1[10], P1[11],          pw3[3] = AF_PKW(P1, 14), pw3); \
    if (GK) { AF_DMA_KB((t) + 3, s_cur * KSLOT); AF_SBAR(); } \
    { C0 = AF_MF(kf[10 % DKC], qr[5 % ND0], C0); sacc += P1[12]; sacc += P1[13]; AF_PIN(sacc); AF_SBAR(); } \
    if (GV) { AF_DMA_V((t) + 1, s_next * VSLOT); AF_SBAR(); } \
    { C1 = AF_MF(kf[11 % DKC], qr[5 % ND0], C1); sacc += P1[14]; sacc += P1[15]; AF_PIN(sacc); AF_SBAR(); } \
    l_reg += sacc; } while (0)
#define AF_PHASE_A8(C0, C1, P0, P1, t, GK, GV) do { \
    AF_VRD(0); float sacc = (P0[0] + P0[1]); \
    AF_GA4(C0 = AF_MF(kf[0], qr[0], zero16), P0[2], P0[3], P0[4], P0[5],       pw0[0] = AF_PKW(P0, 0), pw0[1] = AF_PKW(P0, 2), pw0); \
    AF_VRD(4); AF_GA4(C1 = AF_MF(kf[1], qr[0], zero16), P0[6], P0[7], P0[8], P0[9],       pw0[2] = AF_PKW(P0, 4), pw0[3] = AF_PKW(P0, 6), pw0); \
    AF_VRD(1); AF_GA4(C0 = AF_MF(kf[2], qr[1], C0),     P0[10], P0[11], P0[12], P0[13],   pw1[0] = AF_PKW(P0, 8), pw1[1] = AF_PKW(P0, 10), pw1); \
    AF_VRD(5); AF_GA4(C1 = AF_MF(kf[3], qr[1], C1),     P0[14], P0[15], P1[0], P1[1],     pw1[2] = AF_PKW(P0, 12), pw1[3] = AF_PKW(P0, 14), pw1); \
    AF_VRD(2); AF_GA4(C0 = AF_MF(kf[4], qr[2], C0),     P1[2], P1[3], P1[4], P1[5],       pw2[0] = AF_PKW(P1, 0), pw2[1] = AF_PKW(P1, 2), pw2); \
    AF_VRD(6); AF_GA4(C1 = AF_MF(kf[5], qr[2], C1),     P1[6], P1[7], P1[8], P1[9],       pw2[2] = AF_PKW(P1, 4), pw2[3] = AF_PKW(P1, 6), pw2); \
    AF_VRD(3); AF_GA4(C0 = AF_MF(kf[6], qr[3], C0),     P1[10], P1[11], P1[12], P1[13],   pw3[0] = AF_PKW(P1, 8), pw3[1] = AF_PKW(P1, 10), pw3); \
    AF_VRD(7); AF_GA4(C1 = AF_MF(kf[7], qr[3], C1),     P1[14], P1[15], 0.f, 0.f,         pw3[2] = AF_PKW(P1, 12), pw3[3] = AF_PKW(P1, 14), pw3); \
    l_reg += sacc; \
    if (GK) { AF_DMA_KA((t) + 3, s_cur * KSLOT); } if (GV) { AF_DMA_V((t) + 1, s_next * VSLOT); } } while (0)
#define AF_A4(P, B) do { sacc += P[B]; sacc += P[B + 1]; sacc += P[B + 2]; sacc += P[B + 3]; } while (0)
#define AF_PHASE_A6(C0, C1, P0, P1, t, GK, GV) do { \
    AF_VRD(0); AF_VRD(4); float sacc = (P0[0] + P0[1]); \
    { C0 = AF_MX6(kn0, qn, zero16); sacc += P0[2]; sacc += P0[3]; AF_A4(P0, 4); AF_A4(P0, 8); AF_A4(P0, 12); AF_PIN(sacc); \
      pw0[0] = AF_PKW(P0, 0); pw0[1] = AF_PKW(P0, 2); pw0[2] = AF_PKW(P0, 4); pw0[3] = AF_PKW(P0, 6); AF_PIN(pw0); pw1[0] = AF_PKW(P0, 8); pw1[1] = AF_PKW(P0, 10); pw1[2] = AF_PKW(P0, 12); pw1[3] = AF_PKW(P0, 14); AF_PIN(pw1); AF_SBAR(); } \
    AF_VRD(1); AF_VRD(5); AF_VRD(2); AF_VRD(6); \
    { C1 = AF_MX6(kn1, qn, zero16); AF_A4(P1, 0); AF_A4(P1, 4); AF_A4(P1, 8); AF_A4(P1, 12); AF_PIN(sacc); \
      pw2[0] = AF_PKW(P1, 0); pw2[1] = AF_PKW(P1, 2); pw2[2] = AF_PKW(P1, 4); pw2[3] = AF_PKW(P1, 6); AF_PIN(pw2); pw3[0] = AF_PKW(P1, 8); pw3[1] = AF_PKW(P1, 10); pw3[2] = AF_PKW(P1, 12); pw3[3] = AF_PKW(P1, 14); AF_PIN(pw3); AF_SBAR(); } \
    AF_VRD(3); AF_VRD(7); \
    l_reg += sacc; \
    if (GK) { AF_DMA_KA((t) + 3, s_cur * KSLOT); } if (GV) { AF_DMA_V((t) + 1, s_next * VSLOT); } } while (0)
#define AF_STEP(C0, C1, P0, P1, t, GK, GV, GL) do { AF_SBAR(); \
    const lds_cptr vp_ = vp0 + s_prev * VSLOT; \
    if constexpr (F6) AF_PHASE_A6(C0, C1, P0, P1, t, GK, GV); else if constexpr (DKC == 12) AF_PHASE_A12(C0, C1, P0, P1, t, GK, GV); else AF_PHASE_A8(C0, C1, P0, P1, t, GK, GV); \
    if constexpr (U::HAS_MASK) u.mask(C0, C1, (t), wid, r32, hi); \
    AF_SBAR(); \
    AF_GB(o[0] = AF_MF(AF_PAF(0), AF_VFR(0), o[0]), C0, 0);  AF_KRD(GL, 0); \
    AF_GB(o[1] = AF_MF(AF_PAF(0), AF_VFR(4), o[1]), C0, 4);  AF_KRD(GL, 1); \
    AF_GB(o[0] = AF_MF(AF_PAF(1), AF_VFR(1), o[0]), C0, 8);  AF_KRD(GL, 2); \
    AF_GB(o[1] = AF_MF(AF_PAF(1), AF_VFR(5), o[1]), C0, 12); AF_KRD(GL, 3); \
    AF_GB(o[0] = AF_MF(AF_PAF(2), AF_VFR(2), o[0]), C1, 0);  AF_KRD(GL, 4); \
    AF_GB(o[1] = AF_MF(AF_PAF(2), AF_VFR(6), o[1]), C1, 4);  AF_KRD(GL, 5); \
    AF_GB(o[0] = AF_MF(AF_PAF(3), AF_VFR(3), o[0]), C1, 8); \
    AF_GB(o[1] = AF_MF(AF_PAF(3), AF_VFR(7), o[1]), C1, 12); \
  } while (0)
  int t = 1;
  for (; t + 3 < NT; t += 2) {
    AF_STEP(pB0, pB1, pA0, pA1, t, true, true, true);     AF_WAITN(1, 1); AF_ROT();
    AF_STEP(pA0, pA1, pB0, pB1, t + 1, true, true, true); AF_WAITN(1, 1); AF_ROT();
  }
  AF_STEP(pB0, pB1, pA0, pA1, NT - 3, false, true, true);  AF_WAITN(0, 1); AF_ROT();
  AF_STEP(pA0, pA1, pB0, pB1, NT - 2, false, true, true);  AF_WAIT_BAR(0); AF_ROT();
  AF_STEP(pB0, pB1, pA0, pA1, NT - 1, false, false, false);
  { float sacc = pB0[0] + pB0[1];
#pragma unroll
    for (int r = 2; r < 16; ++r) sacc += pB0[r];
#pragma unroll
    for (int r = 0; r < 16; ++r) sacc += pB1[r];
    l_reg += sacc;
    pw0 = (u32x4){AF_PKW(pB0, 0), AF_PKW(pB0, 2), AF_PKW(pB0, 4), AF_PKW(pB0, 6)}; pw1 = (u32x4){AF_PKW(pB0, 8), AF_PKW(pB0, 10), AF_PKW(pB0, 12), AF_PKW(pB0, 14)};
    pw2 = (u32x4){AF_PKW(pB1, 0), AF_PKW(pB1, 2), AF_PKW(pB1, 4), AF_PKW(pB1, 6)}; pw3 = (u32x4){AF_PKW(pB1, 8), AF_PKW(pB1, 10), AF_PKW(pB1, 12), AF_PKW(pB1, 14)};
    AF_SBAR();
    const lds_cptr vp_ = vp0 + s_cur * VSLOT;
#pragma unroll
    for (int i = 0; i < 8; ++i) { vlo[i] = vtr(vp_ + ((i >> 2) * 4096 + (i & 3) * 1024)); vhi[i] = vtr(vp_ + ((i >> 2) * 4096 + (i & 3) * 1024 + 512)); }
    o[0] = AF_MF(AF_PAF(0), AF_VFR(0), o[0]); o[1] = AF_MF(AF_PAF(0), AF_VFR(4), o[1]);
    o[0] = AF_MF(AF_PAF(1), AF_VFR(1), o[0]); o[1] = AF_MF(AF_PAF(1), AF_VFR(5), o[1]);
    o[0] = AF_MF(AF_PAF(2), AF_VFR(2), o[0]); o[1] = AF_MF(AF_PAF(2), AF_VFR(6), o[1]);
    o[0] = AF_MF(AF_PAF(3), AF_VFR(3), o[0]); o[1] = AF_MF(AF_PAF(3), AF_VFR(7), o[1]); }
  { auto rr = __builtin_amdgcn_permlane32_swap(__float_as_uint(l_reg), __float_as_uint(l_reg), false, false); l_reg = __uint_as_float(rr[0]) + __uint_as_float(rr[1]); }
  l_reg += __builtin_amdgcn_exp2f(u.sink(wid));
  if (hi == 0) wsf[32 + r32] = l_reg; asm volatile("s_waitcnt lgkmcnt(0)" ::: "memory");
  float rli[16];
#pragma unroll
  for (int r = 0; r < 16; ++r) rli[r] = __builtin_amdgcn_rcpf(wsf[32 + crow(r, hi)]);
  bf16* Ow = u.orow0(wid);
  { bf16* stg = (bf16*)(shm + LDS_OST) + wid * 2048;
#pragma unroll
    for (int r = 0; r < 16; ++r) { const int orow = crow(r, hi);
#pragma unroll
      for (int d0 = 0; d0 < 2; ++d0) stg[orow * 64 + d0 * 32 + r32] = (bf16)(cvtpk_s(o[d0][r] * rli[r], 0.f) & 0xffffu); }
    asm volatile("s_waitcnt lgkmcnt(0)" ::: "memory");
#pragma unroll
    for (int i = 0; i < 4; ++i) { const int row = i * 8 + (lane >> 3), ch = lane & 7; const u32x4 v = *(const u32x4*)(stg + row * 64 + ch * 8); *(u32x4*)(Ow + (long)row * 1024 + ch * 8) = v; } }
  asm volatile("s_waitcnt vmcnt(0) lgkmcnt(0)\n\ts_barrier" ::: "memory");
#undef AF_DMA_KA
#undef AF_DMA_KB
#undef AF_DMA_K
#undef AF_DMA_V
#undef AF_WAITN
#undef AF_ROT
#undef AF_PKW
#undef AF_PAF
#undef AF_VFR
#undef AF_PIN
#undef AF_MF
#undef AF_EX
#undef AF_VRD
#undef AF_GA4
#undef AF_GA3
#undef AF_GA2
#undef AF_GB
#undef AF_KRD
#undef AF_PHASE_A12
#undef AF_PHASE_A8
#undef AF_PHASE_A6
#undef AF_A4
#undef AF_MX6
#undef AF_STEP
}

constexpr int ROWS_LAT = 16384;
constexpr float LOG2E_ = 1.4426950408889634f;
__device__ __forceinline__ int clampi(int v, int lo, int hi_) { return v < lo ? lo : (v > hi_ ? hi_ : v); }
struct FDense {
  static constexpr bool HAS_MASK = false;
  const bf16* Q; const bf16* kbase; const bf16* vbase; const bf16* krbase; bf16* O; int b, h, qb; static constexpr int kpitch = 2048, vpitch = 2048; const char* k6base = nullptr;
  __device__ __forceinline__ void init(const bf16* Q_, const bf16* KV, const bf16* KR, bf16* O_, int b_, int h_, int qb_) { Q = Q_; kbase = KV + 64 * h_; vbase = KV + 1024 + 64 * h_; krbase = KR; O = O_; b = b_; h = h_; qb = qb_; }
  __device__ __forceinline__ int nt() const { return 132; }
  __device__ __forceinline__ long trow(int t) const { return t < 4 ? (long)(ROWS_LAT + 256 * b + 64 * t) : (long)(8192 * b + 64 * (t - 4)); }
  __device__ __forceinline__ const bf16* qptr(int wid, int r32, int d0, int hi) const { const bf16* qp = Q + (long)(8192 * b + 256 * qb + 32 * wid + r32) * 1536;
    return d0 < 4 ? qp + 64 * h + 16 * d0 + 8 * hi : qp + 1024 + 32 * h + 16 * (d0 - 4) + 8 * hi; }
  __device__ __forceinline__ void mask(f32x16&, f32x16&, int, int, int, int) const {}
  __device__ __forceinline__ float sink(int) const { return -INFINITY; }
  __device__ __forceinline__ bf16* orow0(int wid) const { return O + (long)(8192 * b + 256 * qb + 32 * wid) * 1024 + 64 * h; }
};
struct FWin {
  static constexpr bool HAS_MASK = true; static constexpr int kpitch = 2304, vpitch = 2304;
  const bf16* QKV; const bf16* kbase; const bf16* vbase; const bf16* krbase; bf16* O; const float* sinkp; int b, n, g, hh, i0, cnt; const char* k6base;
  __device__ __forceinline__ void init(const bf16* QKV_, bf16* O_, const float* sk, int b_, int n_, int g_, int hh_, const char* K6E = nullptr) { QKV = QKV_; O = O_; sinkp = sk; b = b_; n = n_; g = g_; hh = hh_; krbase = nullptr; k6base = K6E + g_ * 3072;
    kbase = QKV_ + 512 + 64 * g_; vbase = QKV_ + 640 + 64 * g_; i0 = (n_ == 0) ? 2 : 0; cnt = (n_ == 0 || n_ == 63) ? 4 : 6; }
  __device__ __forceinline__ int nt() const { return 4 + cnt; }
  __device__ __forceinline__ int kpos0(int t) const { return 128 * (n - 1) + 64 * (i0 + t - 4); }
  __device__ __forceinline__ long trow(int t) const { return t < 4 ? (long)(ROWS_LAT + 256 * b + 64 * t) : (long)(8192 * b + kpos0(t)); }
  __device__ __forceinline__ int head(int wid) const { return 4 * g + 2 * hh + (wid >> 2); }
  __device__ __forceinline__ int qpos0(int wid) const { return 128 * n + 32 * (wid & 3); }
  __device__ __forceinline__ const bf16* qptr(int wid, int r32, int d0, int hi) const { return QKV + (long)(8192 * b + qpos0(wid) + r32) * 2304 + 64 * head(wid) + 16 * d0 + 8 * hi; }
  __device__ __forceinline__ void mask(f32x16& p0, f32x16& p1, int t, int wid, int r32, int hi) const {
    if (t < 4) return;
    const int k0 = kpos0(t), q0 = qpos0(wid);
    if (k0 - (q0 + 31) >= -128 && k0 + 63 - q0 <= 128) return;
    asm volatile("" : "+v"(r32), "+v"(hi));
    const int dq = k0 - (q0 + r32);
#pragma unroll
    for (int r = 0; r < 16; ++r) { const int d = dq + crow(r, hi); if (d > 128 || d < -128) p0[r] = -INFINITY; if (d + 32 > 128 || d + 32 < -128) p1[r] = -INFINITY; }
  }
  __device__ __forceinline__ float sink(int wid) const { return sinkp[head(wid)] * LOG2E_; }
  __device__ __forceinline__ bf16* orow0(int wid) const { return O + (long)(8192 * b + qpos0(wid)) * 1024 + 64 * head(wid); }
};
struct FNa {
  static constexpr bool HAS_MASK = true; static constexpr int kpitch = 2304, vpitch = 2304;
  const bf16* QKV; const bf16* kbase; const bf16* vbase; const bf16* krbase; bf16* O; const float* rpbl; int b, h, R4, krlo, nloc; const char* k6base;
  __device__ __forceinline__ void init(const bf16* QKV_, bf16* O_, const float* rpbl_, int b_, int h_, int R4_, const char* K6E = nullptr) { QKV = QKV_; O = O_; rpbl = rpbl_; b = b_; h = h_; R4 = R4_; krbase = nullptr; k6base = K6E + (2 + h_) * 3072;
    kbase = QKV_ + 1280 + 64 * h_; vbase = QKV_ + 1792 + 64 * h_; krlo = clampi(4 * R4_ - 4, 0, 120); nloc = clampi(4 * R4_ - 1, 0, 120) + 7 - krlo + 1; }
  __device__ __forceinline__ int nt() const { return (4 + nloc + 1) & ~1; }
  __device__ __forceinline__ long trow(int t) const { return (t < 4 || t >= 4 + nloc) ? (long)(ROWS_LAT + 256 * b + 64 * (t & 3)) : (long)(8192 * b + 64 * (krlo + t - 4)); }
  __device__ __forceinline__ int qrow(int wid) const { return 4 * R4 + (wid >> 1); }
  __device__ __forceinline__ const bf16* qptr(int wid, int r32, int d0, int hi) const { return QKV + (long)(8192 * b + 64 * qrow(wid) + 32 * (wid & 1) + r32) * 2304 + 768 + 64 * h + 16 * d0 + 8 * hi; }
  __device__ __forceinline__ void mask(f32x16& p0, f32x16& p1, int t, int wid, int r32, int hi) const {
    if (t < 4) return;
    const int kr = krlo + t - 4, w0 = clampi(qrow(wid) - 4, 0, 120);
    if (t >= 4 + nloc || kr < w0 || kr > w0 + 7) {
#pragma unroll
      for (int r = 0; r < 16; ++r) { p0[r] = -INFINITY; p1[r] = -INFINITY; }
      return; }
    asm volatile("" : "+v"(r32), "+v"(hi));
    const int qc = 32 * (wid & 1) + r32, c0 = clampi(qc - 8, 0, 48);
    const float* pb = rpbl + (kr - qrow(wid) + 7) * 31 + 15 - qc + 4 * hi;
    const unsigned t0 = (unsigned)(4 * hi - c0);
#define AF_PIN16(a) asm volatile("" : "+v"(a[0]), "+v"(a[1]), "+v"(a[2]), "+v"(a[3]), "+v"(a[4]), "+v"(a[5]), "+v"(a[6]), "+v"(a[7]), "+v"(a[8]), "+v"(a[9]), "+v"(a[10]), "+v"(a[11]), "+v"(a[12]), "+v"(a[13]), "+v"(a[14]), "+v"(a[15]))
    float bv[16];
#pragma unroll
    for (int r = 0; r < 16; ++r) bv[r] = pb[(r & 3) + 8 * (r >> 2)];
    AF_PIN16(bv);
#pragma unroll
    for (int r = 0; r < 16; ++r) { const bool ok = (t0 + (unsigned)((r & 3) + 8 * (r >> 2))) < 16u; p0[r] = ok ? p0[r] + bv[r] : -INFINITY; }
#pragma unroll
    for (int r = 0; r < 16; ++r) bv[r] = pb[32 + (r & 3) + 8 * (r >> 2)];
    AF_PIN16(bv);
#pragma unroll
    for (int r = 0; r < 16; ++r) { const bool ok = (t0 + (unsigned)(32 + (r & 3) + 8 * (r >> 2))) < 16u; p1[r] = ok ? p1[r] + bv[r] : -INFINITY; }
#undef AF_PIN16
  }
  __device__ __forceinline__ float sink(int) const { return -INFINITY; }
  __device__ __forceinline__ bf16* orow0(int wid) const { return O + (long)(8192 * b + 64 * qrow(wid) + 32 * (wid & 1)) * 1024 + 512 + 64 * h; }
};
struct FCtx {
  static constexpr bool HAS_MASK = false; static constexpr int kpitch = 2304, vpitch = 2304;
  const bf16* QKV; const bf16* kbase; const bf16* vbase; const bf16* krbase; bf16* O; const float* sinkp; int b, hx, qcol, ocol; const char* k6base;
  __device__ __forceinline__ void init(const bf16* QKV_, bf16* O_, const float* sk, int b_, int hx_, const char* K6E = nullptr) { QKV = QKV_; O = O_; sinkp = sk; b = b_; hx = hx_; krbase = nullptr; k6base = K6E + (hx_ < 8 ? (hx_ >> 2) : 2 + (hx_ - 8)) * 3072;
    if (hx_ < 8) { qcol = 64 * hx_; kbase = QKV_ + 512 + 64 * (hx_ >> 2); vbase = QKV_ + 640 + 64 * (hx_ >> 2); ocol = 64 * hx_; }
    else { const int h = hx_ - 8; qcol = 768 + 64 * h; kbase = QKV_ + 1280 + 64 * h; vbase = QKV_ + 1792 + 64 * h; ocol = 512 + 64 * h; } }
  __device__ __forceinline__ int nt() const { return 4; }
  __device__ __forceinline__ long trow(int t) const { return (long)(ROWS_LAT + 256 * b + 64 * (t & 3)); }
  __device__ __forceinline__ const bf16* qptr(int wid, int r32, int d0, int hi) const { return QKV + (long)(ROWS_LAT + 256 * b + 32 * wid + r32) * 2304 + qcol + 16 * d0 + 8 * hi; }
  __device__ __forceinline__ void mask(f32x16&, f32x16&, int, int, int, int) const {}
  __device__ __forceinline__ float sink(int) const { return hx < 8 ? sinkp[hx] * LOG2E_ : -INFINITY; }
  __device__ __forceinline__ bf16* orow0(int wid) const { return O + (long)(ROWS_LAT + 256 * b + 32 * wid) * 1024 + ocol; }
};
#undef AF_SBAR
#undef AF_WAIT_BAR
}
constexpr int NWAVES = 8;
#ifndef MK_PER_PHASE
#define MK_PER_PHASE 0
#endif
constexpr int BATCH = 2, SEQ = 8192, DM = 1024, CTXL = 256, FF = 4096;
constexpr int ML = BATCH * SEQ, MC = BATCH * CTXL, MR = ML + MC;
constexpr int NQKV = 2304, NCIN = 768, NUQ = 1536, NUKV = 2048;
constexpr float NORM_EPS = 1e-6f;
constexpr int ADA_KS = 16;
constexpr size_t MiB = 1u << 20;
constexpr size_t WS_CTL = 0, CTL_ZERO_BYTES = 64 * 1024;
constexpr size_t WS_MODP = 1 * MiB;
constexpr size_t WS_MOD = 3 * MiB + 512 * 1024;
constexpr size_t WS_ROPE = 3 * MiB + 768 * 1024;
constexpr size_t WS_ROPEP = WS_ROPE + 64 * 1024;
constexpr size_t WS_HPAR = WS_ROPE + 32 * 1024;
constexpr size_t WS_CTXRES = 4 * MiB;
constexpr size_t WS_WQKV = 6 * MiB, WS_WO0 = WS_WQKV + 4608 * 1024, WS_W1_0 = WS_WO0 + 2 * MiB, WS_W2_0 = WS_W1_0 + 8 * MiB, WS_W1_1 = WS_W2_0 + 8 * MiB, WS_W2_1 = WS_W1_1 + 8 * MiB;
constexpr size_t WS_WIN = WS_W2_1 + 8 * MiB, WS_WUQ = WS_WIN + 1536 * 1024, WS_WUKV = WS_WUQ + 1152 * 1024, WS_WO1 = WS_WUKV + 1 * MiB, WS_WEND = WS_WO1 + 2 * MiB;
constexpr size_t WS_AR = 51 * MiB;
static_assert(WS_WEND <= WS_AR, "weights overlap the arena");
constexpr size_t WS_XN = WS_AR, WS_H = WS_AR + 33 * MiB;
constexpr size_t WS_QKV = WS_AR + 33 * MiB, WS_O0 = WS_AR + 108 * MiB;
constexpr size_t WS_CQKV = WS_AR + 33 * MiB, WS_CQN = WS_AR + 58 * MiB, WS_CKVN = WS_AR + 71 * MiB, WS_KR = WS_AR + 80 * MiB, WS_Q1 = WS_AR + 82 * MiB, WS_KV1 = WS_AR + 130 * MiB, WS_O1 = WS_AR;
constexpr size_t WS_K6E = WS_AR + 150 * MiB;
constexpr size_t WS_K6N = WS_AR + 34 * MiB, WS_K6R = WS_AR + 48 * MiB;
constexpr size_t WS_PART5 = WS_AR + 33 * MiB;
constexpr size_t WS_XR = WS_AR + 166 * MiB;
constexpr size_t WS_PART8 = WS_AR + 166 * MiB;
constexpr size_t WS_END = 256 * MiB;
static_assert(WS_PART8 + (size_t)16 * 512 * 1024 * 4 <= WS_END && WS_KV1 + (size_t)MR * NUKV * 2 <= WS_END && WS_H + (size_t)MR * FF * 2 <= WS_END, "d_ws map");
constexpr int CW_BAR = 4096;
constexpr int RING_OFF = 0, RING_BYTES = 131072;
constexpr int LDSCTL_OFF = RING_BYTES, MISC_OFF = LDSCTL_OFF + 320;
constexpr int LDS_BYTES = 147456;
static_assert(att::L_END <= RING_BYTES && attf::LDS_BYTES <= RING_BYTES, "attention LDS");

#define GAS __attribute__((address_space(1)))
#define LAS __attribute__((address_space(3)))
typedef unsigned short bf16;
typedef unsigned v4u __attribute__((ext_vector_type(4)));
typedef unsigned v2u __attribute__((ext_vector_type(2)));
typedef float f32x4 __attribute__((ext_vector_type(4)));
typedef GAS unsigned gu32;
#define RLX_AGENT __ATOMIC_RELAXED, __HIP_MEMORY_SCOPE_AGENT
#define LDS_WAIT() asm volatile("s_waitcnt lgkmcnt(0)" ::: "memory")
#define VM_WAIT() asm volatile("s_waitcnt vmcnt(0)" ::: "memory")
__device__ __forceinline__ unsigned f2bf(float f) { unsigned u = __builtin_bit_cast(unsigned, f); return (u + 0x7fffu + ((u >> 16) & 1u)) >> 16; }
__device__ __forceinline__ unsigned pk2(float lo, float hi) { return f2bf(lo) | (f2bf(hi) << 16); }
__device__ __forceinline__ float bf2f(unsigned short h) { return __builtin_bit_cast(float, (unsigned)h << 16); }
__device__ __forceinline__ float bflo(unsigned w) { return __builtin_bit_cast(float, w << 16); }
__device__ __forceinline__ float bfhi(unsigned w) { return __builtin_bit_cast(float, w & 0xffff0000u); }

#define XB_TMO      128
#define XB_XCNT(j)  (256  + 64 * (j))
#define XB_XSUB(j)  (1280 + 64 * (j))
#define XB_XGEN(j)  (2304 + 64 * (j))
#define XB_TOP      3328
#define XB_TOPGEN   3392
#define XCD_BAR_WORDS 3456
#define XB_SPIN_CAP (1u << 18)

__device__ __forceinline__ unsigned xb_ld(unsigned* p)              { return __hip_atomic_load(p, __ATOMIC_RELAXED, __HIP_MEMORY_SCOPE_AGENT); }
__device__ __forceinline__ unsigned xb_add(unsigned* p, unsigned v) { return __hip_atomic_fetch_add(p, v, __ATOMIC_RELAXED, __HIP_MEMORY_SCOPE_AGENT); }
__device__ __forceinline__ unsigned xb_xcc_id() { return (unsigned)__builtin_amdgcn_s_getreg((3 << 11) | 20) & 0xFu; }
#define XB_SPIN(cond, bar) do { unsigned _sp = 0; while (cond) { __builtin_amdgcn_s_sleep(1); \
    if ((++_sp & 255u) == 0u) { if (xb_ld(&(bar)[XB_TMO])) break; if (_sp > XB_SPIN_CAP) { atomicAdd(&(bar)[XB_TMO], 1u); break; } } } } while (0)

struct XcdBarrier {
    unsigned* bar; unsigned x;
    volatile LAS unsigned* st;
};

__device__ __forceinline__ XcdBarrier xcd_barrier_post(unsigned* bar, volatile LAS unsigned* st) {
    XcdBarrier b; b.bar = bar; b.x = xb_xcc_id(); b.st = st;
    if (threadIdx.x == 0) (void)xb_add(&bar[XB_XCNT(b.x)], 1u);
    return b;
}
__device__ __forceinline__ void xcd_barrier_complete(unsigned* bar, unsigned x, unsigned& nloc, unsigned& nx) {
    const unsigned G = gridDim.x * gridDim.y * gridDim.z;
    unsigned sum, cnt, mine, sp = 0u;
    for (;;) {
        sum = 0u; cnt = 0u; mine = 0u;
#pragma unroll
        for (unsigned j = 0; j < 16; ++j) { const unsigned c = xb_ld(&bar[XB_XCNT(j)]); sum += c; cnt += (c > 0u) ? 1u : 0u; mine = (j == x) ? c : mine; }
        if (sum == G) break;
        __builtin_amdgcn_s_sleep(1);
        if ((++sp & 255u) == 0u) { if (xb_ld(&bar[XB_TMO])) break; if (sp > XB_SPIN_CAP) { atomicAdd(&bar[XB_TMO], 1u); break; } }
    }
    nloc = mine > 0u ? mine : 1u; nx = cnt > 0u ? cnt : 1u;
}

__device__ __forceinline__ void xcd_barrier(const XcdBarrier& b) {
    asm volatile("s_waitcnt vmcnt(0)" ::: "memory");
    __syncthreads();
    if (threadIdx.x == 0) {
        unsigned* bar = b.bar;
        __builtin_amdgcn_s_waitcnt(0);
        unsigned nloc = b.st[0], nx = b.st[1];
        if (nloc == 0u) { xcd_barrier_complete(bar, b.x, nloc, nx); b.st[0] = nloc; b.st[1] = nx; }
        const unsigned old = xb_add(&bar[XB_XSUB(b.x)], 1u);
        const unsigned gen = old / nloc;
        if (old + 1u == (gen + 1u) * nloc) {
            __builtin_amdgcn_fence(__ATOMIC_RELEASE, "agent");
            asm volatile("s_waitcnt vmcnt(0)" ::: "memory");
            const unsigned og = xb_add(&bar[XB_TOP], 1u);
            const unsigned tg = og / nx;
            if (og + 1u == (tg + 1u) * nx) xb_add(&bar[XB_TOPGEN], 1u);
            else XB_SPIN(xb_ld(&bar[XB_TOPGEN]) == tg, bar);
            __builtin_amdgcn_fence(__ATOMIC_ACQUIRE, "agent");
            xb_add(&bar[XB_XGEN(b.x)], 1u);
            asm volatile("s_waitcnt vmcnt(0)" ::: "memory");
        } else {
            XB_SPIN(xb_ld(&bar[XB_XGEN(b.x)]) == gen, bar);
            __builtin_amdgcn_fence(__ATOMIC_ACQUIRE, "agent");
            asm volatile("s_waitcnt vmcnt(0)" ::: "memory");
        }
    }
    __syncthreads();
}


template <int K> __device__ __forceinline__ const float* ldarg() {
    auto ka = __builtin_amdgcn_kernarg_segment_ptr();
    const __attribute__((address_space(1))) float* p; asm volatile("s_load_dwordx2 %0, %1, %2\n\ts_waitcnt lgkmcnt(0)" : "=s"(p) : "s"(ka), "i"(K * 8) : "memory"); return (const float*)p;
}
#define ARG(k) (ldarg<k>())
#define ARG_OUT ((float*)ldarg<28>())
#define ARG_WS ((unsigned char*)ldarg<29>())
struct Frame {
    LAS unsigned char* lds;
    volatile LAS unsigned* MISC;
    gu32* ctl;
    int tid, lane, wave;
    int vcu, G, bx;
    float* out; unsigned char* ws;
};
__device__ __forceinline__ float shx(float v, int mask, int lane) { return __builtin_bit_cast(float, __builtin_amdgcn_ds_bpermute((lane ^ mask) << 2, __builtin_bit_cast(int, v))); }
__device__ __forceinline__ float wave_sum(float v, int lane) {
#pragma unroll
    for (int o = 1; o < 64; o <<= 1) v += shx(v, o, lane);
    return v;
}
__device__ __forceinline__ void p0_transpose_item(const float* W, int K, int N, bf16* WT, int pmode, LAS float* scr, int item, int lane) {
    const int nblk = N / 32, kb = item / nblk, nb = item % nblk, k0 = 64 * kb, n0 = 32 * nb;
    int r0 = n0;
    if (pmode == 1) { const int h = n0 / 96, d = n0 % 96; r0 = d < 64 ? h * 64 + d : 1024 + h * 32 + (d - 64); }
    else if (pmode == 2) { const int h = n0 / 128, d = n0 % 128; r0 = d < 64 ? h * 64 + d : 1024 + h * 64 + (d - 64); }
#pragma unroll 8
    for (int i = 0; i < 32; ++i) { const int kk = 2 * i + (lane >> 5); scr[kk * 33 + (lane & 31)] = W[(size_t)(k0 + kk) * N + n0 + (lane & 31)]; }
    LDS_WAIT(); asm volatile("" ::: "memory");
    const int c = lane & 7;
#pragma unroll
    for (int j = 0; j < 4; ++j) { const int n = (lane >> 3) + 8 * j; const LAS float* s = scr + (8 * c) * 33 + n;
        v4u o; o.x = pk2(s[0 * 33], s[1 * 33]); o.y = pk2(s[2 * 33], s[3 * 33]); o.z = pk2(s[4 * 33], s[5 * 33]); o.w = pk2(s[6 * 33], s[7 * 33]);
        *(GAS v4u*)(WT + (size_t)(r0 + n) * K + k0 + 8 * c) = o; }
    LDS_WAIT(); asm volatile("" ::: "memory");
}
__device__ __forceinline__ float silu_f(float v) { return v / (1.f + __expf(-v)); }

__device__ __forceinline__ void p0_prologue(Frame& F) {
    LAS float* scr = (LAS float*)(F.lds + RING_OFF + F.wave * 16384);
    const float* c = ARG(1); const float* cctx = ARG(3);
    if (F.wave >= 5) {
        for (int it = F.vcu * 3 + (F.wave - 5); it < 2 * 24 * ADA_KS; it += F.G * 3) {
            const int l = it / (24 * ADA_KS), rem = it % (24 * ADA_KS), cg = rem / ADA_KS, ks = rem % ADA_KS;
            const float* W = ARG(4) + (size_t)l * DM * 6144 + cg * 256 + 4 * F.lane;
            f32x4 a0 = {0.f, 0.f, 0.f, 0.f}, a1 = a0, a2 = a0;
            const int kbeg = ks * (DM / ADA_KS);
#pragma unroll 8
            for (int k = kbeg; k < kbeg + DM / ADA_KS; ++k) {
                const f32x4 w = *(const GAS f32x4*)(W + (size_t)k * 6144);
                const float s0 = silu_f(c[k]), s1 = silu_f(c[DM + k]), s2 = silu_f(cctx[k]);
                a0 += w * s0; a1 += w * s1; a2 += w * s2;
            }
            float* P = (float*)(F.ws + WS_MODP) + ((size_t)(ks * 2 + l) * 3) * 6144 + cg * 256 + 4 * F.lane;
            *(GAS f32x4*)(P) = a0; *(GAS f32x4*)(P + 6144) = a1; *(GAS f32x4*)(P + 2 * 6144) = a2;
        }
    } else {
        const int gw = F.vcu * 5 + F.wave, NGW = F.G * 5;
        constexpr int I_QKV = 16 * 72, I_O = 16 * 32, I_1 = 16 * 128, I_2 = 64 * 32, I_IN = 16 * 21, I_UQ = 6 * 48, I_UKV = 4 * 64;
        constexpr int NITEMS = I_QKV + I_O + 2 * I_1 + 2 * I_2 + I_IN + I_UQ + I_UKV + I_O;
        for (int it = gw; it < NITEMS; it += NGW) {
            int r = it;
            if (r < I_QKV) { p0_transpose_item(ARG(10), DM, NQKV, (bf16*)(F.ws + WS_WQKV), 0, scr, r, F.lane); continue; } r -= I_QKV;
            if (r < I_O) { p0_transpose_item(ARG(11), DM, DM, (bf16*)(F.ws + WS_WO0), 0, scr, r, F.lane); continue; } r -= I_O;
            if (r < I_1) { p0_transpose_item(ARG(8), DM, FF, (bf16*)(F.ws + WS_W1_0), 0, scr, r, F.lane); continue; } r -= I_1;
            if (r < I_1) { p0_transpose_item(ARG(8) + (size_t)DM * FF, DM, FF, (bf16*)(F.ws + WS_W1_1), 0, scr, r, F.lane); continue; } r -= I_1;
            if (r < I_2) { p0_transpose_item(ARG(9), FF, DM, (bf16*)(F.ws + WS_W2_0), 0, scr, r, F.lane); continue; } r -= I_2;
            if (r < I_2) { p0_transpose_item(ARG(9) + (size_t)DM * FF, FF, DM, (bf16*)(F.ws + WS_W2_1), 0, scr, r, F.lane); continue; } r -= I_2;
            if (r < I_IN) { p0_transpose_item(ARG(18), DM, 672, (bf16*)(F.ws + WS_WIN), 0, scr, r, F.lane); continue; } r -= I_IN;
            if (r < I_UQ) { p0_transpose_item(ARG(21), 384, NUQ, (bf16*)(F.ws + WS_WUQ), 1, scr, r, F.lane); continue; } r -= I_UQ;
            if (r < I_UKV) { p0_transpose_item(ARG(22), 256, NUKV, (bf16*)(F.ws + WS_WUKV), 2, scr, r, F.lane); continue; } r -= I_UKV;
            p0_transpose_item(ARG(27), DM, DM, (bf16*)(F.ws + WS_WO1), 0, scr, r, F.lane);
        }
    }
    if (F.bx == 1 % F.G) {
        float* rt = (float*)(F.ws + WS_ROPE);
        for (int e = F.tid; e < 128 * 16; e += NWAVES * 64) { const int pos = e >> 4, i = e & 15; const float inv = exp2f(-(float)i * (13.287712379549449f / 16.f));
            float x = (float)pos * inv * 0.15915494309189535f; x -= rintf(x); const float c_ = __builtin_amdgcn_cosf(x), s_ = __builtin_amdgcn_sinf(x); rt[e] = c_; rt[2048 + e] = s_; ((unsigned*)(F.ws + WS_ROPEP))[e] = pk2(c_, s_); }
        for (int e = F.tid; e < 128 * 8; e += NWAVES * 64) { const int pos = e >> 3, i = e & 7; const float inv = exp2f(-(float)i * (13.287712379549449f / 8.f));
            float x = (float)pos * inv * 0.15915494309189535f; x -= rintf(x); const float c_ = __builtin_amdgcn_cosf(x), s_ = __builtin_amdgcn_sinf(x); rt[4096 + e] = c_; rt[5120 + e] = s_; ((unsigned*)(F.ws + WS_ROPEP))[2048 + e] = pk2(c_, s_); }
    }
    if (F.bx == 3 % F.G && F.tid < 64) {
        float* hp = (float*)(F.ws + WS_HPAR); const int i = F.tid;
        hp[i] = ARG(12)[i]; hp[64 + i] = ARG(13)[i]; hp[128 + i] = ARG(15)[i]; hp[192 + i] = ARG(16)[i]; hp[256 + i] = ARG(23)[i]; hp[320 + i] = ARG(24)[i & 31]; hp[384 + i] = ARG(25)[i];
        float a = fabsf(ARG(23)[i]), b_ = fabsf(ARG(25)[i]), c_ = fabsf(ARG(24)[i & 31]), d_ = fabsf(ARG(26)[i & 31]);
#pragma unroll
        for (int o_ = 1; o_ < 64; o_ <<= 1) { a = fmaxf(a, shx(a, o_, i)); b_ = fmaxf(b_, shx(b_, o_, i)); c_ = fmaxf(c_, shx(c_, o_, i)); d_ = fmaxf(d_, shx(d_, o_, i)); }
        const float bound = (64.f * a * b_ + 32.f * c_ * d_) * (0.10206207261596575f * 1.4426950408889634f);
        if (i == 0) hp[448] = (bound < 64.f && fmaxf(fmaxf(a, b_), fmaxf(c_, d_)) < 3.f) ? 1.f : 0.f;
        { float a2 = fabsf(ARG(12)[i]), b2 = fabsf(ARG(13)[i]), c2 = fabsf(ARG(15)[i]), d2 = fabsf(ARG(16)[i]), e2 = 0.f, f2 = fabsf(ARG(14)[i & 7]);
          for (int j = i; j < 8 * 465; j += 64) e2 = fmaxf(e2, fabsf(ARG(17)[j]));
#pragma unroll
          for (int o_ = 1; o_ < 64; o_ <<= 1) { a2 = fmaxf(a2, shx(a2, o_, i)); b2 = fmaxf(b2, shx(b2, o_, i)); c2 = fmaxf(c2, shx(c2, o_, i)); d2 = fmaxf(d2, shx(d2, o_, i)); e2 = fmaxf(e2, shx(e2, o_, i)); f2 = fmaxf(f2, shx(f2, o_, i)); }
          const float bound0 = fmaxf(fmaxf(8.f * a2 * b2, 8.f * c2 * d2 + e2), f2) * 1.4426950408889634f;
          if (i == 0) hp[449] = (bound0 < 64.f && fmaxf(fmaxf(a2, b2), fmaxf(c2, d2)) < 3.f) ? 1.f : 0.f; }
    }
    if (F.bx == 2 % F.G) {
        GAS v4u* z = (GAS v4u*)((bf16*)(F.ws + WS_WIN) + (size_t)672 * DM);
        unsigned zz = 0u; asm volatile("" : "+v"(zz));
        for (int e = F.tid; e < 96 * DM / 8; e += NWAVES * 64) z[e] = (v4u){zz, zz, zz, zz};
    }
}

__device__ __forceinline__ void norm_phase(Frame& F, const float* src_lat, const float* src_ctx, int nrows, const float* gw_, int layer, int which  , bool from_partials, const float* parts = nullptr, int nparts = 0, bool lat_bf16 = false) {
    LAS float* gl = (LAS float*)(F.lds + RING_OFF); LAS float* scl = gl + 1024; LAS float* shl = scl + 3 * 1024;
    const float* modp = (const float*)(F.ws + WS_MODP); const float* mod = (const float*)(F.ws + WS_MOD); const float* ada_b = ARG(5);
    const int offsh = which * 3072, offsc = which * 3072 + 1024;
    for (int i = F.tid; i < 1024; i += NWAVES * 64) {
        gl[i] = gw_[i];
#pragma unroll
        for (int cnd = 0; cnd < 3; ++cnd) {
            float sh, sc;
            if (from_partials) { sh = ada_b[layer * 6144 + offsh + i]; sc = ada_b[layer * 6144 + offsc + i];
                float ph[ADA_KS], pc[ADA_KS];
#pragma unroll
                for (int ks = 0; ks < ADA_KS; ++ks) { const float* p = modp + ((size_t)(ks * 2 + layer) * 3 + cnd) * 6144; ph[ks] = p[offsh + i]; pc[ks] = p[offsc + i]; }
#pragma unroll
                for (int ks = 0; ks < ADA_KS; ++ks) { sh += ph[ks]; sc += pc[ks]; } }
            else { sh = mod[(layer * 3 + cnd) * 6144 + offsh + i]; sc = mod[(layer * 3 + cnd) * 6144 + offsc + i]; }
            scl[cnd * 1024 + i] = 1.f + sc; shl[cnd * 1024 + i] = sh;
        }
    }
    if (from_partials) {
        float* modw = (float*)(F.ws + WS_MOD);
        for (int e = F.vcu * (NWAVES * 64) + F.tid; e < 2 * 3 * 6144; e += F.G * NWAVES * 64) {
            const int l = e / (3 * 6144), rem = e % (3 * 6144), cnd = rem / 6144, col = rem % 6144;
            float v = ada_b[l * 6144 + col];
            float pv[ADA_KS];
#pragma unroll
            for (int ks = 0; ks < ADA_KS; ++ks) pv[ks] = modp[((size_t)(ks * 2 + l) * 3 + cnd) * 6144 + col];
#pragma unroll
            for (int ks = 0; ks < ADA_KS; ++ks) v += pv[ks];
            modw[e] = v;
        }
    }
    __syncthreads();
    bf16* XN = (bf16*)(F.ws + WS_XN);
    const int gw = F.vcu * NWAVES + F.wave, NGW = F.G * NWAVES;
    for (int m = gw; m < nrows; m += NGW) {
        const float* xrow = m < ML ? src_lat + (size_t)m * DM : src_ctx + (size_t)(m - ML) * DM;
        const int cnd = m < SEQ ? 0 : (m < ML ? 1 : 2);
        const GAS f32x4* xr = (const GAS f32x4*)xrow + F.lane;
        f32x4 v[4]; float s = 0.f;
        if (lat_bf16 && m < ML) {
            const GAS v2u* xb = (const GAS v2u*)((const bf16*)src_lat + (size_t)m * DM) + F.lane;
            v2u w[4];
#pragma unroll
            for (int j = 0; j < 4; ++j) w[j] = xb[64 * j];
#pragma unroll
            for (int j = 0; j < 4; ++j) v[j] = f32x4{bflo(w[j].x), bfhi(w[j].x), bflo(w[j].y), bfhi(w[j].y)};
        } else {
#pragma unroll
            for (int j = 0; j < 4; ++j) v[j] = xr[64 * j];
        }
        if (nparts > 0 && m >= ML) {
            for (int p = 0; p < nparts; p += 4) {
                const GAS f32x4* pr = (const GAS f32x4*)(parts + (size_t)p * (512 * 1024) + (size_t)(m - ML) * DM) + F.lane;
                f32x4 w[4][4];
#pragma unroll
                for (int q = 0; q < 4; ++q)
#pragma unroll
                    for (int j = 0; j < 4; ++j) w[q][j] = pr[(size_t)q * (512 * 1024 / 4) + 64 * j];
#pragma unroll
                for (int j = 0; j < 4; ++j) v[j] += (w[0][j] + w[1][j]) + (w[2][j] + w[3][j]); }
            GAS f32x4* cr = (GAS f32x4*)((float*)(F.ws + WS_CTXRES) + (size_t)(m - ML) * DM) + F.lane;
#pragma unroll
            for (int j = 0; j < 4; ++j) cr[64 * j] = v[j];
        }
#pragma unroll
        for (int j = 0; j < 4; ++j) s += (v[j].x * v[j].x + v[j].y * v[j].y) + (v[j].z * v[j].z + v[j].w * v[j].w);
        const float rstd = 1.f / sqrtf(wave_sum(s, F.lane) * (1.f / DM) + NORM_EPS);
        if (from_partials && m >= ML) { GAS f32x4* cr = (GAS f32x4*)((float*)(F.ws + WS_CTXRES) + (size_t)(m - ML) * DM) + F.lane;
#pragma unroll
            for (int j = 0; j < 4; ++j) cr[64 * j] = v[j]; }
        GAS v2u* o8 = (GAS v2u*)(XN + (size_t)m * DM) + F.lane;
#pragma unroll
        for (int j = 0; j < 4; ++j) { const int col = 4 * F.lane + 256 * j;
            const f32x4 g = *(const LAS f32x4*)(gl + col), sc = *(const LAS f32x4*)(scl + cnd * 1024 + col), sh = *(const LAS f32x4*)(shl + cnd * 1024 + col);
            const f32x4 y = (v[j] * rstd) * g * sc + sh;
            v2u w; w.x = pk2(y.x, y.y); w.y = pk2(y.z, y.w); o8[64 * j] = w; }
    }
    __syncthreads();
}

__device__ __forceinline__ void unpack8(const v4u w, float (&x)[8]) { x[0] = bflo(w.x); x[1] = bfhi(w.x); x[2] = bflo(w.y); x[3] = bfhi(w.y); x[4] = bflo(w.z); x[5] = bfhi(w.z); x[6] = bflo(w.w); x[7] = bfhi(w.w); }
__device__ __forceinline__ v4u pack8(const float (&x)[8]) { v4u w; w.x = pk2(x[0], x[1]); w.y = pk2(x[2], x[3]); w.z = pk2(x[4], x[5]); w.w = pk2(x[6], x[7]); return w; }

__device__ __forceinline__ void qknorm_phase(Frame& F) {
    bf16* QKV = (bf16*)(F.ws + WS_QKV);
    const float* rt = (const float*)(F.ws + WS_ROPE);
    const float* nw[4] = {ARG(12), ARG(13), ARG(15), ARG(16)};
    const float qscale = 0.125f * att::LOG2E;
    const int gw = F.vcu * NWAVES + F.wave, NGW = F.G * NWAVES;
    const int lane = F.lane, grp = lane >> 3, l8 = lane & 7;
    for (int m = gw; m < MR; m += NGW) {
        const bool lat = m < ML; const int t = m & (SEQ - 1); const int prow = t >> 6, pcol = t & 63;
        GAS v4u* rowp = (GAS v4u*)(QKV + (size_t)m * NQKV);
#pragma unroll
        for (int pass = 0; pass < 4; ++pass) {
            int type;
            if (pass == 0) type = 1; else if (pass == 1) type = grp < 2 ? 2 : (grp < 4 ? 0 : 3); else if (pass == 2) type = grp < 4 ? 3 : 4; else type = grp < 4 ? 4 : 0;
            const v4u w = rowp[pass * 64 + lane];
            float x[8]; unpack8(w, x);
            float ss = 0.f;
#pragma unroll
            for (int j = 0; j < 8; ++j) ss += x[j] * x[j];
            ss += shx(ss, 1, F.lane); ss += shx(ss, 2, F.lane); ss += shx(ss, 4, F.lane);
            const float rstd = 1.f / sqrtf(ss * (1.f / 64.f) + NORM_EPS);
            const float* g = type == 1 ? nw[0] : (type == 2 ? nw[1] : (type == 3 ? nw[2] : nw[3]));
            const f32x4 g0 = *(const GAS f32x4*)(g + l8 * 8), g1 = *(const GAS f32x4*)(g + l8 * 8 + 4);
            x[0] *= rstd * g0.x; x[1] *= rstd * g0.y; x[2] *= rstd * g0.z; x[3] *= rstd * g0.w; x[4] *= rstd * g1.x; x[5] *= rstd * g1.y; x[6] *= rstd * g1.z; x[7] *= rstd * g1.w;
            float px[8];
#pragma unroll
            for (int j = 0; j < 8; ++j) px[j] = shx(x[j], 2, F.lane);
            if (lat && (type == 1 || type == 2)) {
                const int pos = (l8 & 4) ? pcol : prow; const float* cs = rt + pos * 16 + (l8 & 1) * 8;
                const f32x4 c0 = *(const GAS f32x4*)(cs), c1 = *(const GAS f32x4*)(cs + 4), s0 = *(const GAS f32x4*)(cs + 2048), s1 = *(const GAS f32x4*)(cs + 2052);
                const float cc[8] = {c0.x, c0.y, c0.z, c0.w, c1.x, c1.y, c1.z, c1.w}, sn[8] = {s0.x, s0.y, s0.z, s0.w, s1.x, s1.y, s1.z, s1.w};
                const float sgn = (l8 & 2) ? 1.f : -1.f;
#pragma unroll
                for (int j = 0; j < 8; ++j) x[j] = x[j] * cc[j] + sgn * px[j] * sn[j];
            }
            if (type == 1 || type == 3) {
#pragma unroll
                for (int j = 0; j < 8; ++j) x[j] *= qscale;
            }
            if (type != 0) rowp[pass * 64 + lane] = pack8(x);
        }
    }
}

__device__ __forceinline__ void cnorm_phase(Frame& F) {
    const bf16* CQKV = (const bf16*)(F.ws + WS_CQKV); bf16* CQN = (bf16*)(F.ws + WS_CQN); bf16* CKVN = (bf16*)(F.ws + WS_CKVN); bf16* KR = (bf16*)(F.ws + WS_KR);
    const float* rt = (const float*)(F.ws + WS_ROPE) + 4096;
    const float* gq = ARG(19); const float* gkv = ARG(20); const float* gkr = ARG(26);
    const int gw = F.vcu * NWAVES + F.wave, NGW = F.G * NWAVES; const int lane = F.lane;
    for (int m = gw; m < MR; m += NGW) {
        const bool lat = m < ML; const int t = m & (SEQ - 1); const int prow = t >> 6, pcol = t & 63;
        const GAS v4u* rowp = (const GAS v4u*)(CQKV + (size_t)m * NCIN);
        const v4u w0 = rowp[lane]; v4u w1 = {0u, 0u, 0u, 0u}; if (lane < 32) w1 = rowp[64 + lane];
        float x0[8], x1[8]; unpack8(w0, x0); unpack8(w1, x1);
        float s0 = 0.f, s1 = 0.f;
#pragma unroll
        for (int j = 0; j < 8; ++j) { s0 += x0[j] * x0[j]; s1 += x1[j] * x1[j]; }
        const float ssq = wave_sum(lane < 48 ? s0 : 0.f, F.lane);
        const float sskv = wave_sum((lane >= 48 ? s0 : 0.f) + (lane < 16 ? s1 : 0.f), F.lane);
        const float sskr = wave_sum((lane >= 16 && lane < 20) ? s1 : 0.f, F.lane);
        const float rq = 1.f / sqrtf(ssq * (1.f / 384.f) + NORM_EPS), rkv = 1.f / sqrtf(sskv * (1.f / 256.f) + NORM_EPS), rkr = 1.f / sqrtf(sskr * (1.f / 32.f) + NORM_EPS);
        { const float* g = lane < 48 ? gq + lane * 8 : gkv + (lane - 48) * 8; const float r = lane < 48 ? rq : rkv;
          const f32x4 g0 = *(const GAS f32x4*)(g), g1 = *(const GAS f32x4*)(g + 4);
          float y[8] = {x0[0] * r * g0.x, x0[1] * r * g0.y, x0[2] * r * g0.z, x0[3] * r * g0.w, x0[4] * r * g1.x, x0[5] * r * g1.y, x0[6] * r * g1.z, x0[7] * r * g1.w};
          if (lane < 48) *(GAS v4u*)(CQN + (size_t)m * 384 + lane * 8) = pack8(y); else *(GAS v4u*)(CKVN + (size_t)m * 256 + (lane - 48) * 8) = pack8(y); }
        { const int li = lane < 16 ? lane : (lane < 20 ? lane - 16 : 0);
          const float* g = lane < 16 ? gkv + 128 + li * 8 : gkr + li * 8; const float r = lane < 16 ? rkv : rkr;
          const f32x4 g0 = *(const GAS f32x4*)(g), g1 = *(const GAS f32x4*)(g + 4);
          float y[8] = {x1[0] * r * g0.x, x1[1] * r * g0.y, x1[2] * r * g0.z, x1[3] * r * g0.w, x1[4] * r * g1.x, x1[5] * r * g1.y, x1[6] * r * g1.z, x1[7] * r * g1.w};
          float py[8];
#pragma unroll
          for (int j = 0; j < 8; ++j) py[j] = shx(y[j], 1, F.lane);
          if (lat && lane >= 16 && lane < 20) {
              const int pos = (lane & 2) ? pcol : prow; const float* cs = rt + pos * 8;
              const f32x4 c0 = *(const GAS f32x4*)(cs), c1 = *(const GAS f32x4*)(cs + 4), sa = *(const GAS f32x4*)(cs + 1024), sb = *(const GAS f32x4*)(cs + 1028);
              const float cc[8] = {c0.x, c0.y, c0.z, c0.w, c1.x, c1.y, c1.z, c1.w}, sn[8] = {sa.x, sa.y, sa.z, sa.w, sb.x, sb.y, sb.z, sb.w};
              const float sgn = (lane & 1) ? 1.f : -1.f;
#pragma unroll
              for (int j = 0; j < 8; ++j) y[j] = y[j] * cc[j] + sgn * py[j] * sn[j];
          }
          if (lane < 16) *(GAS v4u*)(CKVN + (size_t)m * 256 + 128 + lane * 8) = pack8(y);
          else if (lane < 20) *(GAS v4u*)(KR + (size_t)m * 32 + (lane - 16) * 8) = pack8(y); }
    }
}

__device__ __forceinline__ void hnorm_phase(Frame& F) {
    bf16* Q = (bf16*)(F.ws + WS_Q1); bf16* KV = (bf16*)(F.ws + WS_KV1);
    const float* rt = (const float*)(F.ws + WS_ROPE) + 4096;
    const float* gqn = ARG(23); const float* gqr = ARG(24); const float* gkn = ARG(25);
    const float qscale = 0.10206207261596575f * att::LOG2E;
    const int gw = F.vcu * NWAVES + F.wave, NGW = F.G * NWAVES; const int lane = F.lane, l8 = lane & 7, l4 = lane & 3;
    for (int m = gw; m < MR; m += NGW) {
        const bool lat = m < ML; const int t = m & (SEQ - 1); const int prow = t >> 6, pcol = t & 63;
        { GAS v4u* rowp = (GAS v4u*)(KV + (size_t)m * NUKV);
          const f32x4 g0 = *(const GAS f32x4*)(gkn + l8 * 8), g1 = *(const GAS f32x4*)(gkn + l8 * 8 + 4);
#pragma unroll
          for (int pass = 0; pass < 2; ++pass) {
              float x[8]; unpack8(rowp[pass * 64 + lane], x); float ss = 0.f;
#pragma unroll
              for (int j = 0; j < 8; ++j) ss += x[j] * x[j];
              ss += shx(ss, 1, F.lane); ss += shx(ss, 2, F.lane); ss += shx(ss, 4, F.lane);
              const float r = 1.f / sqrtf(ss * (1.f / 64.f) + NORM_EPS);
              x[0] *= r * g0.x; x[1] *= r * g0.y; x[2] *= r * g0.z; x[3] *= r * g0.w; x[4] *= r * g1.x; x[5] *= r * g1.y; x[6] *= r * g1.z; x[7] *= r * g1.w;
              rowp[pass * 64 + lane] = pack8(x); } }
        if (lat) {
            GAS v4u* rowp = (GAS v4u*)(Q + (size_t)m * NUQ);
            { const f32x4 g0 = *(const GAS f32x4*)(gqn + l8 * 8), g1 = *(const GAS f32x4*)(gqn + l8 * 8 + 4);
#pragma unroll
              for (int pass = 0; pass < 2; ++pass) {
                  float x[8]; unpack8(rowp[pass * 64 + lane], x); float ss = 0.f;
#pragma unroll
                  for (int j = 0; j < 8; ++j) ss += x[j] * x[j];
                  ss += shx(ss, 1, F.lane); ss += shx(ss, 2, F.lane); ss += shx(ss, 4, F.lane);
                  const float r = qscale / sqrtf(ss * (1.f / 64.f) + NORM_EPS);
                  x[0] *= r * g0.x; x[1] *= r * g0.y; x[2] *= r * g0.z; x[3] *= r * g0.w; x[4] *= r * g1.x; x[5] *= r * g1.y; x[6] *= r * g1.z; x[7] *= r * g1.w;
                  rowp[pass * 64 + lane] = pack8(x); } }
            {
              const f32x4 g0 = *(const GAS f32x4*)(gqr + l4 * 8), g1 = *(const GAS f32x4*)(gqr + l4 * 8 + 4);
              float x[8]; unpack8(rowp[128 + lane], x); float ss = 0.f;
#pragma unroll
              for (int j = 0; j < 8; ++j) ss += x[j] * x[j];
              ss += shx(ss, 1, F.lane); ss += shx(ss, 2, F.lane);
              const float r = 1.f / sqrtf(ss * (1.f / 32.f) + NORM_EPS);
              x[0] *= r * g0.x; x[1] *= r * g0.y; x[2] *= r * g0.z; x[3] *= r * g0.w; x[4] *= r * g1.x; x[5] *= r * g1.y; x[6] *= r * g1.z; x[7] *= r * g1.w;
              float px[8];
#pragma unroll
              for (int j = 0; j < 8; ++j) px[j] = shx(x[j], 1, F.lane);
              const int pos = (l4 & 2) ? pcol : prow; const float* cs = rt + pos * 8;
              const f32x4 c0 = *(const GAS f32x4*)(cs), c1 = *(const GAS f32x4*)(cs + 4), sa = *(const GAS f32x4*)(cs + 1024), sb = *(const GAS f32x4*)(cs + 1028);
              const float cc[8] = {c0.x, c0.y, c0.z, c0.w, c1.x, c1.y, c1.z, c1.w}, sn[8] = {sa.x, sa.y, sa.z, sa.w, sb.x, sb.y, sb.z, sb.w};
              const float sgn = (l4 & 1) ? 1.f : -1.f;
#pragma unroll
              for (int j = 0; j < 8; ++j) x[j] = (x[j] * cc[j] + sgn * px[j] * sn[j]) * qscale;
              rowp[128 + lane] = pack8(x); }
        }
    }
}

__device__ __forceinline__ void kr6_pass(Frame& F) {
    if (((const float*)(F.ws + WS_HPAR))[448] == 0.f) return;
    const bf16* KR = (const bf16*)(F.ws + WS_KR); unsigned char* K6R = (unsigned char*)(F.ws + WS_K6R);
    for (int r = F.vcu * (NWAVES * 64) + F.tid; r < MR; r += F.G * (NWAVES * 64)) {
        const GAS v4u* rp = (const GAS v4u*)(KR + (size_t)r * 32);
        v4u w[4] = {rp[0], rp[1], rp[2], rp[3]};
#pragma unroll
        for (int q = 0; q < 4; ++q) { float x[8]; unpack8(w[q], x);
#pragma unroll
            for (int j = 0; j < 8; ++j) x[j] *= 1.5349124f;
            w[q] = pack8(x); }
        const attd::u32x6 c = attd::to_fp6(w[0], w[1], w[2], w[3]);
        unsigned char* img = K6R + (size_t)(r >> 6) * 2048; const int key = r & 63;
        *(GAS v4u*)(img + key * 16) = (v4u){c[0], c[1], c[2], c[3]}; *(GAS v2u*)(img + 1024 + key * 8) = (v2u){c[4], c[5]};
    }
}
__device__ __forceinline__ void attn0_phase(Frame& F) {
    att::lchar* lds = (att::lchar*)(F.lds + RING_OFF);
    const att::bf16* QKV = (const att::bf16*)(F.ws + WS_QKV); att::bf16* O = (att::bf16*)(F.ws + WS_O0);
    const bool fast = __builtin_amdgcn_readfirstlane(__builtin_bit_cast(int, ((const float*)(F.ws + WS_HPAR))[449])) != 0;
    const char* K6E = (const char*)(F.ws + WS_K6E);
    char* shm = (char*)(F.lds + RING_OFF);
    for (int ui = F.vcu; ui < 1056; ui += F.G) {
        if (ui < 512) {
            const int b = ui >> 8, h = (ui >> 5) & 7, R4 = ui & 31;
            const float* rpb = ARG(17) + h * 465;
            if (fast) {
                float* rl = (float*)(shm + attf::LDS_RPB);
                for (int i = F.tid; i < 465; i += NWAVES * 64) rl[i] = rpb[i] * att::LOG2E;
                __syncthreads();
                attf::FNa fu; fu.init((const attf::bf16*)QKV, (attf::bf16*)O, rl, b, h, R4, K6E);
                attf::fast_unit<8, attf::FNa, true>(fu, shm, F.tid);
            } else {
                att::UNa u; u.QKV = QKV; u.O = O; u.rpbl = (const LAS float*)(lds + att::L_RPB); u.b = b; u.h = h; u.R4 = R4; u.init();
                for (int i = F.tid; i < 465; i += NWAVES * 64) ((LAS float*)(lds + att::L_RPB))[i] = rpb[i] * att::LOG2E;
                att::unit<8, att::UNa>(u, lds, F.tid);
            }
        } else if (ui < 1024) {
            const int v = ui - 512;
            if (fast) { attf::FWin fu; fu.init((const attf::bf16*)QKV, (attf::bf16*)O, ARG(14), v >> 8, (v >> 2) & 63, (v >> 1) & 1, v & 1, K6E); attf::fast_unit<8, attf::FWin, true>(fu, shm, F.tid); }
            else { att::UWin u; u.QKV = QKV; u.O = O; u.sinkp = ARG(14); u.b = v >> 8; u.n = (v >> 2) & 63; u.g = (v >> 1) & 1; u.hh = v & 1; u.init(); att::unit<8, att::UWin>(u, lds, F.tid); }
        } else {
            const int v = ui - 1024;
            if (fast) { attf::FCtx fu; fu.init((const attf::bf16*)QKV, (attf::bf16*)O, ARG(14), v >> 4, v & 15, K6E); attf::fast_unit<8, attf::FCtx, true>(fu, shm, F.tid); }
            else { att::UCtx u; u.QKV = QKV; u.O = O; u.sinkp = ARG(14); u.b = v >> 4; u.hx = v & 15; u.init(); att::unit<8, att::UCtx>(u, lds, F.tid); }
        }
    }
}
__device__ __forceinline__ void attn1_phase(Frame& F) {
    att::lchar* lds = (att::lchar*)(F.lds + RING_OFF);
    const bool fast = __builtin_amdgcn_readfirstlane(__builtin_bit_cast(int, ((const float*)(F.ws + WS_HPAR))[448])) != 0;
    const bool g256 = F.G == 256; const int x = F.vcu >> 5, j = F.vcu & 31;
    const int nit = g256 ? 4 : (F.vcu < 1024 ? (1024 - F.vcu + F.G - 1) / F.G : 0);
    for (int i = 0; i < nit; ++i) {
        const int ui = g256 ? ((x * 4 + i) * 32 + j) : F.vcu + i * F.G;
        if (fast) attd::dense_unit(ui >> 9, (ui >> 5) & 15, ui & 31, (const attd::bf16*)(F.ws + WS_Q1), (const attd::bf16*)(F.ws + WS_KV1), (const char*)(F.ws + WS_K6N), (const char*)(F.ws + WS_K6R), (attd::bf16*)(F.ws + WS_O1), (char*)(F.lds + RING_OFF), F.tid);
        else {
        att::UDense u; u.Q = (const att::bf16*)(F.ws + WS_Q1); u.KV = (const att::bf16*)(F.ws + WS_KV1); u.KR = (const att::bf16*)(F.ws + WS_KR); u.O = (att::bf16*)(F.ws + WS_O1);
        u.b = ui >> 9; u.h = (ui >> 5) & 15; u.qb = ui & 31;
        att::unit<12, att::UDense>(u, lds, F.tid); }
    }
}

#ifndef PHASE_MASK
#define PHASE_MASK 0xFFFFFu
#endif
#ifndef PHASE_REP
#define PHASE_REP 0u
#endif
struct Args { const float* in[28]; float* out; unsigned char* ws; int ph_lo, ph_hi; };
constexpr int N_PHASES = 19;
__global__ void __launch_bounds__(NWAVES * 64, 2) fwd_kernel(Args args) {
    extern __shared__ __attribute__((aligned(16))) unsigned char lds[];
    for (int u = threadIdx.x; u < (LDS_BYTES - LDSCTL_OFF) / 4; u += NWAVES * 64) ((LAS unsigned*)((LAS unsigned char*)lds + LDSCTL_OFF))[u] = 0u;
    __syncthreads();
    if (!MK_PER_PHASE) (void)xcd_barrier_post((unsigned*)((gu32*)(ARG_WS + WS_CTL) + CW_BAR), (volatile LAS unsigned*)((LAS unsigned char*)lds + MISC_OFF) + 8);
    for (int ph2 = 2 * args.ph_lo; ph2 < 2 * args.ph_hi; ++ph2) {
        const int ph = ph2 >> 1; if ((ph2 & 1) && !((PHASE_REP >> ph) & 1)) continue;
        if (ph == 3 || ph == 14) continue;
        Frame F;
        { int t_ = threadIdx.x; asm volatile("" : "+v"(t_)); int b_ = blockIdx.x; asm volatile("" : "+s"(b_)); int g_ = gridDim.x; asm volatile("" : "+s"(g_)); F.tid = t_; F.bx = b_; F.G = g_; }
        F.lds = (LAS unsigned char*)lds; F.MISC = (volatile LAS unsigned*)(F.lds + MISC_OFF);
        F.lane = F.tid & 63; F.wave = __builtin_amdgcn_readfirstlane(F.tid >> 6);
        F.vcu = (F.G % 8 == 0) ? (F.bx % 8) * (F.G / 8) + F.bx / 8 : F.bx;
        F.ws = ARG_WS; F.out = ARG_OUT; F.ctl = (gu32*)(F.ws + WS_CTL);
        XcdBarrier bar; bar.bar = (unsigned*)(F.ctl + CW_BAR); bar.x = xb_xcc_id(); bar.st = F.MISC + 8;
        float* ctxres = (float*)(F.ws + WS_CTXRES);
        const float* mod = (const float*)(F.ws + WS_MOD);
        int gk = 0, xrows = 0, xS = 0;
        pg8::Gemm g{nullptr, nullptr, 0, 0, 0}; pg8::EpiAny ea{0, nullptr, nullptr, nullptr, nullptr, 0, 0};
        switch (ph) {
        case 0: if (!((PHASE_MASK >> 0) & 1)) break; p0_prologue(F); break;
        case 1: if (!((PHASE_MASK >> 1) & 1)) break; norm_phase(F, ARG(0), ARG(2), MR, ARG(6), 0, 0, true); break;
        case 2: if (!((PHASE_MASK >> 2) & 1)) break; gk = 1; g = pg8::Gemm{(const bf16*)(F.ws + WS_XN), (const bf16*)(F.ws + WS_WQKV), MR, NQKV, DM}; ea = pg8::EpiAny{3, (const float*)(F.ws + WS_HPAR), (void*)(F.ws + WS_QKV), (float*)(F.ws + WS_K6E), (const float*)(F.ws + WS_ROPEP), NQKV, 0}; break;
        case 4: if (!((PHASE_MASK >> 4) & 1)) break; attn0_phase(F); break;
        case 5: if (!((PHASE_MASK >> 5) & 1)) break; gk = 2; g = pg8::Gemm{(const bf16*)(F.ws + WS_O0), (const bf16*)(F.ws + WS_WO0), ML, DM, DM}; xrows = MC; xS = 2; ea = pg8::EpiAny{2, ARG(0), (void*)F.out, (float*)(F.ws + WS_PART5), mod + 2048, 0, 2}; break;
        case 6: if (!((PHASE_MASK >> 6) & 1)) break; norm_phase(F, F.out, ctxres, MR, ARG(7), 0, 1, false, (const float*)(F.ws + WS_PART5), 4, true); break;
        case 7: if (!((PHASE_MASK >> 7) & 1)) break; gk = 1; g = pg8::Gemm{(const bf16*)(F.ws + WS_XN), (const bf16*)(F.ws + WS_W1_0), MR, FF, DM}; ea = pg8::EpiAny{1, nullptr, (void*)(F.ws + WS_H), nullptr, nullptr, FF, 1}; break;
        case 8: if (!((PHASE_MASK >> 8) & 1)) break; gk = 2; g = pg8::Gemm{(const bf16*)(F.ws + WS_H), (const bf16*)(F.ws + WS_W2_0), ML, DM, FF}; xrows = MC; xS = 4; ea = pg8::EpiAny{2, F.out, (void*)F.out, (float*)(F.ws + WS_PART8), mod + 5120, 0, 3}; break;
        case 9: if (!((PHASE_MASK >> 9) & 1)) break; norm_phase(F, F.out, ctxres, MR, ARG(6) + DM, 1, 0, false, (const float*)(F.ws + WS_PART8), 16, true); break;
        case 10: if (!((PHASE_MASK >> 10) & 1)) break; gk = 1; g = pg8::Gemm{(const bf16*)(F.ws + WS_XN), (const bf16*)(F.ws + WS_WIN), MR, NCIN, DM}; ea = pg8::EpiAny{1, nullptr, (void*)(F.ws + WS_CQKV), nullptr, nullptr, NCIN, 0}; break;
        case 11: if (!((PHASE_MASK >> 11) & 1)) break; cnorm_phase(F); break;
        case 12: if (!((PHASE_MASK >> 12) & 1)) break; kr6_pass(F); gk = 1; g = pg8::Gemm{(const bf16*)(F.ws + WS_CQN), (const bf16*)(F.ws + WS_WUQ), ML, NUQ, 384}; ea = pg8::EpiAny{3, (const float*)(F.ws + WS_HPAR), (void*)(F.ws + WS_Q1), nullptr, (const float*)(F.ws + WS_ROPEP), NUQ, 1}; break;
        case 13: if (!((PHASE_MASK >> 13) & 1)) break; gk = 1; g = pg8::Gemm{(const bf16*)(F.ws + WS_CKVN), (const bf16*)(F.ws + WS_WUKV), MR, NUKV, 256}; ea = pg8::EpiAny{3, (const float*)(F.ws + WS_HPAR), (void*)(F.ws + WS_KV1), (float*)(F.ws + WS_K6N), (const float*)(F.ws + WS_ROPEP), NUKV, 2}; break;
        case 15: if (!((PHASE_MASK >> 15) & 1)) break; attn1_phase(F); break;
        case 16: if (!((PHASE_MASK >> 16) & 1)) break; gk = 2; g = pg8::Gemm{(const bf16*)(F.ws + WS_O1), (const bf16*)(F.ws + WS_WO1), ML, DM, DM}; ea = pg8::EpiAny{2, F.out, (void*)(F.ws + WS_XR), ctxres, mod + 3 * 6144 + 2048, 0, 3}; break;
        case 17: if (!((PHASE_MASK >> 17) & 1)) break; norm_phase(F, (const float*)(F.ws + WS_XR), ctxres, ML, ARG(7) + DM, 1, 1, false, nullptr, 0, true); break;
        case 18: if (!((PHASE_MASK >> 18) & 1)) break; gk = 1; g = pg8::Gemm{(const bf16*)(F.ws + WS_XN), (const bf16*)(F.ws + WS_W1_1), ML, FF, DM}; ea = pg8::EpiAny{1, nullptr, (void*)(F.ws + WS_H), nullptr, nullptr, FF, 1}; break;
        case 19: if (!((PHASE_MASK >> 19) & 1)) break; gk = 2; g = pg8::Gemm{(const bf16*)(F.ws + WS_H), (const bf16*)(F.ws + WS_W2_1), ML, DM, FF}; ea = pg8::EpiAny{2, (const float*)(F.ws + WS_XR), (void*)F.out, ctxres, mod + 3 * 6144 + 5120, 0, 1}; break;
        default: break;
        }
        ea.scr = F.lds + LDSCTL_OFF + 4096;
        if (gk != 0) { pg8::StaticOrder S; S.init(g.M, g.N, g.K, F.G, F.bx, xrows, xS); pg8::gemm_phase<pg8::EpiAny, pg8::StaticOrder, true, true>(F.lds + RING_OFF, g, S, ea, F.tid); }
        const bool last_ = (ph == args.ph_hi - 1) && ((ph2 & 1) || !((PHASE_REP >> ph) & 1));
        if (!MK_PER_PHASE && !last_ && ph != 12) xcd_barrier(bar);
        else __syncthreads();
    }
}

extern "C" void kernel_launch(void* const* d_in, const int* in_sizes, int n_in, void* d_out, int out_size, void* d_ws, size_t ws_size, hipStream_t stream) {
    static int grid = 0;
    if (grid == 0) {
        if (n_in != 28 || in_sizes[0] != ML * DM || out_size != ML * DM || ws_size < WS_END) { fprintf(stderr, "kernel_launch: unexpected shapes: n_in %d in0 %d out %d ws %zu\n", n_in, n_in > 0 ? in_sizes[0] : -1, out_size, ws_size); grid = -1; return; }
        int dev = 0, cus = 0, per_cu = 0;
        if (hipGetDevice(&dev) != hipSuccess || hipDeviceGetAttribute(&cus, hipDeviceAttributeMultiprocessorCount, dev) != hipSuccess) { fprintf(stderr, "kernel_launch: device query failed\n"); grid = -1; return; }
        if (hipFuncSetAttribute((const void*)fwd_kernel, hipFuncAttributeMaxDynamicSharedMemorySize, LDS_BYTES) != hipSuccess) { fprintf(stderr, "kernel_launch: hipFuncSetAttribute failed\n"); grid = -1; return; }
        if (hipOccupancyMaxActiveBlocksPerMultiprocessor(&per_cu, (const void*)fwd_kernel, NWAVES * 64, LDS_BYTES) != hipSuccess || per_cu < 1)
            fprintf(stderr, "kernel_launch: note: occupancy query reports %d workgroups per CU\n", per_cu);
        (void)hipGetLastError();
        grid = cus;
    }
    if (grid < 0) return;
    if (hipMemsetAsync((char*)d_ws + WS_CTL, 0, CTL_ZERO_BYTES, stream) != hipSuccess) { fprintf(stderr, "kernel_launch: hipMemsetAsync failed\n"); return; }
    Args a{};
    for (int i = 0; i < 28; ++i) a.in[i] = (const float*)d_in[i];
    a.out = (float*)d_out; a.ws = (unsigned char*)d_ws;
#if MK_PER_PHASE
    for (int ph = 0; ph <= N_PHASES; ++ph) { a.ph_lo = ph; a.ph_hi = ph + 1; hipLaunchKernelGGL(fwd_kernel, dim3(grid), dim3(NWAVES * 64), LDS_BYTES, stream, a); }
#else
    a.ph_lo = 0; a.ph_hi = N_PHASES + 1;
    hipLaunchKernelGGL(fwd_kernel, dim3(grid), dim3(NWAVES * 64), LDS_BYTES, stream, a);
#endif
    const hipError_t le = hipPeekAtLastError();
    if (le != hipSuccess) fprintf(stderr, "kernel_launch: launch failed: %s\n", hipGetErrorName(le));
}
```

Before: 1.614 ms.

## Run layer-0 QKV projection in FP8 with scaled MFMA and FP8 activations

The first norm phase now writes its normalized activations as FP8, and the layer-0 QKV weights are transposed to FP8 with a fixed power-of-two prescale. The QKV GEMM runs through a new MX8 path using the 16x16x128 scaled f8f6f4 MFMA, with the byte-level K halved so the existing tiling and LDS staging are reused. This halves the bytes moved and raises matrix throughput for that projection, at the cost of FP8 rounding error in Q/K/V. Alongside this, global-to-LDS staging is rewritten as inline asm that sets M0 directly, the MFMA scale constants are held in registers, and the thread id is derived from mbcnt.

```diff
diff --git a/kernel.hip b/kernel.hip
--- a/kernel.hip
+++ b/kernel.hip
@@ -18,7 +18,7 @@
 __host__ __device__ __forceinline__ int perm32(int rho) { const int n = rho >> 4, i = rho & 15; return 8 * (i >> 2) + 4 * n + (i & 3); }
 
 struct Unit { int pm, pn, kinfo; };
-struct Gemm { const bf16_t* A; const bf16_t* Bt; int M, N, K; };
+struct Gemm { const bf16_t* A; const bf16_t* Bt; int M, N, K; int mx = 0; };
 
 struct StaticOrder {
     int nM, nN, nwg, G, c, ntK;
@@ -205,10 +205,12 @@
     }
 };
 
-template <class Epi, class Sched, bool ALIGN_EPI = false, bool SP2 = false>
+template <class Epi, class Sched, bool ALIGN_EPI = false, bool SP2 = false, bool MX8 = false>
 __device__ __forceinline__ void gemm_phase(PG8_LAS unsigned char* lds, const Gemm g, const Sched& S, const Epi& E, const int tid) {
     const int wid = __builtin_amdgcn_readfirstlane(tid >> 6), lane = tid & 63, wr = wid >> 2, wc = wid & 3, fr = lane & 15, fq = lane >> 4;
     const int K = g.K;
+    typedef int i32x4_t __attribute__((ext_vector_type(4)));
+    int scw_ = 0x7a7a7a7a, sca_ = 0x7f7f7f7f; asm volatile("" : "+v"(scw_), "+v"(sca_));
     unsigned voffA[2], voffB[2];
 #pragma unroll
     for (int i = 0; i < 2; ++i) { int R, C; stage_rc(tid * 16 + i * 8192, R, C); const int Rb = E.headmode() ? (64 * (R >> 5) + perm32(R & 31)) : (E.perm() ? ((R & ~31) + perm32(R & 31)) : R);
@@ -221,12 +223,18 @@
     const int aoff = lds_byte(wr * 64 + fr, fq * 8), boff = lds_byte(wc * 32 + fr, fq * 8);
 #define PG8_SA(b, h) (((b) * 2 + (h)) * HTB)
 #define PG8_SB(b, h) ((4 + (b) * 2 + (h)) * HTB)
-#define PG8_STAGE(bufoff, gbase, voff) do { _Pragma("unroll") for (int _i = 0; _i < 2; ++_i) \
-        __builtin_amdgcn_global_load_lds((const unsigned*)((const char*)(gbase) + (voff)[_i]), (PG8_LAS unsigned*)(lds + (bufoff) + ldsw + _i * 8192), 16, 0, 0); } while (0)
+    const unsigned ldsb = (unsigned)(uintptr_t)lds + ldsw;
+#define PG8_STAGE(bufoff, gbase, voff) do { _Pragma("unroll") for (int _i = 0; _i < 2; ++_i) { unsigned keep_; \
+        asm volatile("s_mov_b32 %0, m0\n\ts_mov_b32 m0, %3\n\ts_nop 0\n\tglobal_load_lds_dwordx4 %1, %2\n\ts_mov_b32 m0, %0" : "=&s"(keep_) : "v"((voff)[_i]), "s"((const char*)(gbase)), "s"(ldsb + (unsigned)((bufoff) + _i * 8192)) : "memory"); } } while (0)
 #define PG8_LDA(dst, b, h) do { _Pragma("unroll") for (int m = 0; m < 4; ++m) _Pragma("unroll") for (int k = 0; k < 2; ++k) dst[m][k] = *(const PG8_LAS bf16x8*)(lds + PG8_SA(b, h) + aoff + m * 2048 + k * 1024); } while (0)
 #define PG8_LDB(dst, b, h) do { _Pragma("unroll") for (int n = 0; n < 2; ++n) _Pragma("unroll") for (int k = 0; k < 2; ++k) dst[n][k] = *(const PG8_LAS bf16x8*)(lds + PG8_SB(b, h) + boff + n * 2048 + k * 1024); } while (0)
-#define PG8_MMA(ai, bj, At, Bt) do { __builtin_amdgcn_s_setprio(1); _Pragma("unroll") for (int m = 0; m < 4; ++m) _Pragma("unroll") for (int n = 0; n < 2; ++n) _Pragma("unroll") for (int k = 0; k < 2; ++k) \
-        acc[ai][bj][m][n] = __builtin_amdgcn_mfma_f32_16x16x32_bf16(Bt[n][k], At[m][k], acc[ai][bj][m][n], 0, 0, 0); __builtin_amdgcn_s_setprio(0); } while (0)
+#define PG8_CAT(x, y) __builtin_shufflevector(__builtin_bit_cast(i32x4_t, x), __builtin_bit_cast(i32x4_t, y), 0, 1, 2, 3, 4, 5, 6, 7)
+#define PG8_MMA(ai, bj, At, Bt) do { __builtin_amdgcn_s_setprio(1); \
+        if constexpr (MX8) { _Pragma("unroll") for (int m = 0; m < 4; ++m) _Pragma("unroll") for (int n = 0; n < 2; ++n) \
+            acc[ai][bj][m][n] = __builtin_amdgcn_mfma_scale_f32_16x16x128_f8f6f4(PG8_CAT(Bt[n][0], Bt[n][1]), PG8_CAT(At[m][0], At[m][1]), acc[ai][bj][m][n], 0, 0, 0, scw_, 0, sca_); } \
+        else { _Pragma("unroll") for (int m = 0; m < 4; ++m) _Pragma("unroll") for (int n = 0; n < 2; ++n) _Pragma("unroll") for (int k = 0; k < 2; ++k) \
+            acc[ai][bj][m][n] = __builtin_amdgcn_mfma_f32_16x16x32_bf16(Bt[n][k], At[m][k], acc[ai][bj][m][n], 0, 0, 0); } \
+        __builtin_amdgcn_s_setprio(0); } while (0)
 #define PG8_WAIT_V(n) asm volatile("s_waitcnt vmcnt(" #n ")" ::: "memory")
 #define PG8_WAIT_L(n) asm volatile("s_waitcnt lgkmcnt(" #n ")" ::: "memory")
 #define PG8_BAR __builtin_amdgcn_s_barrier()
@@ -317,6 +325,7 @@
 #undef PG8_SA
 #undef PG8_SB
 #undef PG8_STAGE
+#undef PG8_CAT
 #undef PG8_LDA
 #undef PG8_LDB
 #undef PG8_MMA
@@ -578,7 +587,8 @@
   int s_prev = 0, s_cur = 0, s_next = 1;
 #define AF_ROT() do { s_prev = s_cur; s_cur = s_next; s_next = (s_next == 2) ? 0 : s_next + 1; } while (0)
 #define AF_MF(a, b, c) __builtin_amdgcn_mfma_f32_32x32x16_bf16(a, b, c, 0, 0, 0)
-#define AF_MX(a, b, c) __builtin_amdgcn_mfma_scale_f32_32x32x64_f8f6f4(a, b, c, 2, 2, 0, 0x7b7b7b7b, 0, 0x7f7f7f7f)
+  int sck_ = 0x7b7b7b7b, scq_ = 0x7f7f7f7f; asm volatile("" : "+v"(sck_), "+v"(scq_));
+#define AF_MX(a, b, c) __builtin_amdgcn_mfma_scale_f32_32x32x64_f8f6f4(a, b, c, 2, 2, 0, sck_, 0, scq_)
 #define AF_EX(v) __builtin_amdgcn_exp2f(v)
   const f32x16 zero16 = f32x16{};
   AF_WAIT_BAR(0);
@@ -751,7 +761,8 @@
   AF_DMA_K(0, 0); AF_DMA_V(0, 0); AF_DMA_K(1, KSLOT); AF_DMA_K(2, 2 * KSLOT);
   float l_reg = 0.f; f32x16 o[2]; o[0] = f32x16{}; o[1] = f32x16{};
   f32x16 pA0, pA1, pB0, pB1; bf16x8 kf[DKC]; i32x8 kn0, kn1;
-#define AF_MX6(a, b, c) __builtin_amdgcn_mfma_scale_f32_32x32x64_f8f6f4(a, b, c, 2, 2, 0, 0x7b7b7b7b, 0, 0x7f7f7f7f)
+  int sck_ = 0x7b7b7b7b, scq_ = 0x7f7f7f7f; asm volatile("" : "+v"(sck_), "+v"(scq_));
+#define AF_MX6(a, b, c) __builtin_amdgcn_mfma_scale_f32_32x32x64_f8f6f4(a, b, c, 2, 2, 0, sck_, 0, scq_)
   int s_prev = 0, s_cur = 0, s_next = 1;
 #define AF_ROT() do { s_prev = s_cur; s_cur = s_next; s_next = (s_next == 2) ? 0 : s_next + 1; } while (0)
   AF_WAITN(2, 1);
@@ -1142,7 +1153,8 @@
     for (int o = 1; o < 64; o <<= 1) v += shx(v, o, lane);
     return v;
 }
-__device__ __forceinline__ void p0_transpose_item(const float* W, int K, int N, bf16* WT, int pmode, LAS float* scr, int item, int lane) {
+__device__ __forceinline__ unsigned pk4f8(float a, float b, float c, float d) { int w = 0; w = __builtin_amdgcn_cvt_pk_fp8_f32(a, b, w, false); w = __builtin_amdgcn_cvt_pk_fp8_f32(c, d, w, true); return (unsigned)w; }
+__device__ __forceinline__ void p0_transpose_item(const float* W, int K, int N, bf16* WT, int pmode, LAS float* scr, int item, int lane, bool f8 = false) {
     const int nblk = N / 32, kb = item / nblk, nb = item % nblk, k0 = 64 * kb, n0 = 32 * nb;
     int r0 = n0;
     if (pmode == 1) { const int h = n0 / 96, d = n0 % 96; r0 = d < 64 ? h * 64 + d : 1024 + h * 32 + (d - 64); }
@@ -1153,6 +1165,9 @@
     const int c = lane & 7;
 #pragma unroll
     for (int j = 0; j < 4; ++j) { const int n = (lane >> 3) + 8 * j; const LAS float* s = scr + (8 * c) * 33 + n;
+        if (f8) {
+            v2u o; o.x = pk4f8(s[0 * 33] * 32.f, s[1 * 33] * 32.f, s[2 * 33] * 32.f, s[3 * 33] * 32.f); o.y = pk4f8(s[4 * 33] * 32.f, s[5 * 33] * 32.f, s[6 * 33] * 32.f, s[7 * 33] * 32.f);
+            *(GAS v2u*)((unsigned char*)WT + (size_t)(r0 + n) * K + k0 + 8 * c) = o; continue; }
         v4u o; o.x = pk2(s[0 * 33], s[1 * 33]); o.y = pk2(s[2 * 33], s[3 * 33]); o.z = pk2(s[4 * 33], s[5 * 33]); o.w = pk2(s[6 * 33], s[7 * 33]);
         *(GAS v4u*)(WT + (size_t)(r0 + n) * K + k0 + 8 * c) = o; }
     LDS_WAIT(); asm volatile("" ::: "memory");
@@ -1183,7 +1198,7 @@
         constexpr int NITEMS = I_QKV + I_O + 2 * I_1 + 2 * I_2 + I_IN + I_UQ + I_UKV + I_O;
         for (int it = gw; it < NITEMS; it += NGW) {
             int r = it;
-            if (r < I_QKV) { p0_transpose_item(ARG(10), DM, NQKV, (bf16*)(F.ws + WS_WQKV), 0, scr, r, F.lane); continue; } r -= I_QKV;
+            if (r < I_QKV) { p0_transpose_item(ARG(10), DM, NQKV, (bf16*)(F.ws + WS_WQKV), 0, scr, r, F.lane, true); continue; } r -= I_QKV;
             if (r < I_O) { p0_transpose_item(ARG(11), DM, DM, (bf16*)(F.ws + WS_WO0), 0, scr, r, F.lane); continue; } r -= I_O;
             if (r < I_1) { p0_transpose_item(ARG(8), DM, FF, (bf16*)(F.ws + WS_W1_0), 0, scr, r, F.lane); continue; } r -= I_1;
             if (r < I_1) { p0_transpose_item(ARG(8) + (size_t)DM * FF, DM, FF, (bf16*)(F.ws + WS_W1_1), 0, scr, r, F.lane); continue; } r -= I_1;
@@ -1224,7 +1239,7 @@
     }
 }
 
-__device__ __forceinline__ void norm_phase(Frame& F, const float* src_lat, const float* src_ctx, int nrows, const float* gw_, int layer, int which  , bool from_partials, const float* parts = nullptr, int nparts = 0, bool lat_bf16 = false) {
+__device__ __forceinline__ void norm_phase(Frame& F, const float* src_lat, const float* src_ctx, int nrows, const float* gw_, int layer, int which  , bool from_partials, const float* parts = nullptr, int nparts = 0, bool lat_bf16 = false, bool xn_fp8 = false) {
     LAS float* gl = (LAS float*)(F.lds + RING_OFF); LAS float* scl = gl + 1024; LAS float* shl = scl + 3 * 1024;
     const float* modp = (const float*)(F.ws + WS_MODP); const float* mod = (const float*)(F.ws + WS_MOD); const float* ada_b = ARG(5);
     const int offsh = which * 3072, offsc = which * 3072 + 1024;
@@ -1296,11 +1311,13 @@
 #pragma unroll
             for (int j = 0; j < 4; ++j) cr[64 * j] = v[j]; }
         GAS v2u* o8 = (GAS v2u*)(XN + (size_t)m * DM) + F.lane;
+        GAS unsigned* o4 = (GAS unsigned*)((unsigned char*)XN + (size_t)m * DM) + F.lane;
 #pragma unroll
         for (int j = 0; j < 4; ++j) { const int col = 4 * F.lane + 256 * j;
             const f32x4 g = *(const LAS f32x4*)(gl + col), sc = *(const LAS f32x4*)(scl + cnd * 1024 + col), sh = *(const LAS f32x4*)(shl + cnd * 1024 + col);
             const f32x4 y = (v[j] * rstd) * g * sc + sh;
-            v2u w; w.x = pk2(y.x, y.y); w.y = pk2(y.z, y.w); o8[64 * j] = w; }
+            if (xn_fp8) o4[64 * j] = pk4f8(y.x, y.y, y.z, y.w);
+            else { v2u w; w.x = pk2(y.x, y.y); w.y = pk2(y.z, y.w); o8[64 * j] = w; } }
     }
     __syncthreads();
 }
@@ -1522,11 +1539,12 @@
     for (int u = threadIdx.x; u < (LDS_BYTES - LDSCTL_OFF) / 4; u += NWAVES * 64) ((LAS unsigned*)((LAS unsigned char*)lds + LDSCTL_OFF))[u] = 0u;
     __syncthreads();
     if (!MK_PER_PHASE) (void)xcd_barrier_post((unsigned*)((gu32*)(ARG_WS + WS_CTL) + CW_BAR), (volatile LAS unsigned*)((LAS unsigned char*)lds + MISC_OFF) + 8);
+    const int wv0_ = __builtin_amdgcn_readfirstlane((int)threadIdx.x >> 6);
     for (int ph2 = 2 * args.ph_lo; ph2 < 2 * args.ph_hi; ++ph2) {
         const int ph = ph2 >> 1; if ((ph2 & 1) && !((PHASE_REP >> ph) & 1)) continue;
         if (ph == 3 || ph == 14) continue;
         Frame F;
-        { int t_ = threadIdx.x; asm volatile("" : "+v"(t_)); int b_ = blockIdx.x; asm volatile("" : "+s"(b_)); int g_ = gridDim.x; asm volatile("" : "+s"(g_)); F.tid = t_; F.bx = b_; F.G = g_; }
+        { int t_ = wv0_ * 64 + (int)__builtin_amdgcn_mbcnt_hi(~0u, __builtin_amdgcn_mbcnt_lo(~0u, 0u)); asm volatile("" : "+v"(t_)); int b_ = blockIdx.x; asm volatile("" : "+s"(b_)); int g_ = gridDim.x; asm volatile("" : "+s"(g_)); F.tid = t_; F.bx = b_; F.G = g_; }
         F.lds = (LAS unsigned char*)lds; F.MISC = (volatile LAS unsigned*)(F.lds + MISC_OFF);
         F.lane = F.tid & 63; F.wave = __builtin_amdgcn_readfirstlane(F.tid >> 6);
         F.vcu = (F.G % 8 == 0) ? (F.bx % 8) * (F.G / 8) + F.bx / 8 : F.bx;
@@ -1535,11 +1553,11 @@
         float* ctxres = (float*)(F.ws + WS_CTXRES);
         const float* mod = (const float*)(F.ws + WS_MOD);
         int gk = 0, xrows = 0, xS = 0;
-        pg8::Gemm g{nullptr, nullptr, 0, 0, 0}; pg8::EpiAny ea{0, nullptr, nullptr, nullptr, nullptr, 0, 0};
+        pg8::Gemm g{nullptr, nullptr, 0, 0, 0, 0}; pg8::EpiAny ea{0, nullptr, nullptr, nullptr, nullptr, 0, 0};
         switch (ph) {
         case 0: if (!((PHASE_MASK >> 0) & 1)) break; p0_prologue(F); break;
-        case 1: if (!((PHASE_MASK >> 1) & 1)) break; norm_phase(F, ARG(0), ARG(2), MR, ARG(6), 0, 0, true); break;
-        case 2: if (!((PHASE_MASK >> 2) & 1)) break; gk = 1; g = pg8::Gemm{(const bf16*)(F.ws + WS_XN), (const bf16*)(F.ws + WS_WQKV), MR, NQKV, DM}; ea = pg8::EpiAny{3, (const float*)(F.ws + WS_HPAR), (void*)(F.ws + WS_QKV), (float*)(F.ws + WS_K6E), (const float*)(F.ws + WS_ROPEP), NQKV, 0}; break;
+        case 1: if (!((PHASE_MASK >> 1) & 1)) break; norm_phase(F, ARG(0), ARG(2), MR, ARG(6), 0, 0, true, nullptr, 0, false, true); break;
+        case 2: if (!((PHASE_MASK >> 2) & 1)) break; gk = 1; g = pg8::Gemm{(const bf16*)(F.ws + WS_XN), (const bf16*)(F.ws + WS_WQKV), MR, NQKV, DM / 2, 1}; ea = pg8::EpiAny{3, (const float*)(F.ws + WS_HPAR), (void*)(F.ws + WS_QKV), (float*)(F.ws + WS_K6E), (const float*)(F.ws + WS_ROPEP), NQKV, 0}; break;
         case 4: if (!((PHASE_MASK >> 4) & 1)) break; attn0_phase(F); break;
         case 5: if (!((PHASE_MASK >> 5) & 1)) break; gk = 2; g = pg8::Gemm{(const bf16*)(F.ws + WS_O0), (const bf16*)(F.ws + WS_WO0), ML, DM, DM}; xrows = MC; xS = 2; ea = pg8::EpiAny{2, ARG(0), (void*)F.out, (float*)(F.ws + WS_PART5), mod + 2048, 0, 2}; break;
         case 6: if (!((PHASE_MASK >> 6) & 1)) break; norm_phase(F, F.out, ctxres, MR, ARG(7), 0, 1, false, (const float*)(F.ws + WS_PART5), 4, true); break;
@@ -1558,7 +1576,9 @@
         default: break;
         }
         ea.scr = F.lds + LDSCTL_OFF + 4096;
-        if (gk != 0) { pg8::StaticOrder S; S.init(g.M, g.N, g.K, F.G, F.bx, xrows, xS); pg8::gemm_phase<pg8::EpiAny, pg8::StaticOrder, true, true>(F.lds + RING_OFF, g, S, ea, F.tid); }
+        if (gk != 0) { pg8::StaticOrder S; S.init(g.M, g.N, g.K, F.G, F.bx, xrows, xS);
+            if (g.mx) pg8::gemm_phase<pg8::EpiAny, pg8::StaticOrder, true, true, true>(F.lds + RING_OFF, g, S, ea, F.tid);
+            else pg8::gemm_phase<pg8::EpiAny, pg8::StaticOrder, true, true, false>(F.lds + RING_OFF, g, S, ea, F.tid); }
         const bool last_ = (ph == args.ph_hi - 1) && ((ph2 & 1) || !((PHASE_REP >> ph) & 1));
         if (!MK_PER_PHASE && !last_ && ph != 12) xcd_barrier(bar);
         else __syncthreads();
```

Result: no change. 1.590 ms (-1.5%).
